# Optimization experiments

Hardware: AMD Instinct MI355X
Metric: run time of the kernel (lower is better)

## Reference

```python
"""One inference step of a hybrid diffusion / flow-matching backbone (2 layers).

Every layer: adaLN-modulated RMSNorm -> ONE combined input projection whose columns are
partitioned among four parallel head groups (each 256 wide):
  A multi-head latent attention (low-rank KV latent + decoupled 2-D axial rotary key),
  B bidirectional RG-LRU (centred width-4 depthwise conv, block-diagonal gates, one scan per direction),
  C multi-scale centred pooling mixer (windows 2/4/8/16, mean minus self, per-group linear, per-channel scale),
  D differential attention (two softmax maps per head, learned lambda, per-head RMSNorm),
concatenated -> ONE output projection -> gated residual; then adaLN-modulated RMSNorm ->
SwiGLU FFN -> gated residual. Final RMSNorm.

Context tokens are an un-noised prefix sharing all weights, modulated by c_ctx, reading only
context. Latent tokens (grid row = t // GRID_W, col = t % GRID_W) read all context + all latent.

Inputs:
  x_prompt (BATCH, SEQ, D_MODEL)            context tokens of new requests (group i)
  x_sample (DEC_BATCH, DEC_SEQ, D_MODEL)    noisy latent tokens (group ii)
  cache_mla_ckv   (DEC_BATCH, DEPTH, PAST_LEN, MLA_KV_RANK)       normalised KV latent of context
  cache_mla_krope (DEC_BATCH, DEPTH, PAST_LEN, MLA_ROPE)          decoupled key (no position) of context
  cache_diff_k    (DEC_BATCH, DEPTH, PAST_LEN, DIFF_HEADS, 2, DIFF_DIM)
  cache_diff_v    (DEC_BATCH, DEPTH, PAST_LEN, DIFF_HEADS, 2*DIFF_DIM)
  state_lru       (DEC_BATCH, DEPTH, 2, LRU_WIDTH)                final context scan state [fwd, bwd]
  c (DEC_BATCH, D_MODEL), c_ctx (D_MODEL,), then weights stacked over DEPTH.
Returns (y_prompt, y_sample, new_mla_ckv, new_mla_krope, new_diff_k, new_diff_v, new_state_lru):
  y_prompt (BATCH, SEQ, D_MODEL), y_sample (DEC_BATCH, DEC_SEQ, D_MODEL),
  new_mla_ckv (BATCH, DEPTH, SEQ, MLA_KV_RANK), new_mla_krope (BATCH, DEPTH, SEQ, MLA_ROPE),
  new_diff_k (BATCH, DEPTH, SEQ, DIFF_HEADS, 2, DIFF_DIM), new_diff_v (BATCH, DEPTH, SEQ, DIFF_HEADS, 2*DIFF_DIM),
  new_state_lru (BATCH, DEPTH, 2, LRU_WIDTH).
"""
import math
import jax, jax.numpy as jnp
from jax import lax

D_MODEL = 1024
BATCH = 16
SEQ = 256
DEPTH = 2
DEC_BATCH = 8
DEC_SEQ = 4096
PAST_LEN = 512

GRID_W = 64
MIX_WIDTH = D_MODEL
GROUP_WIDTH = MIX_WIDTH // 4
MLA_HEADS = 4
MLA_NOPE = 64
MLA_ROPE = 32
MLA_V = 64
MLA_Q_RANK = 192
MLA_KV_RANK = 128
LRU_WIDTH = GROUP_WIDTH
LRU_BLOCKS = 4
LRU_CONV = 4
LRU_C = 8.0
POOL_WINDOWS = (2, 4, 8, 16)
POOL_CH = GROUP_WIDTH // len(POOL_WINDOWS)
DIFF_HEADS = 4
DIFF_DIM = GROUP_WIDTH // (2 * DIFF_HEADS)
FF_HIDDEN = -(-8 * D_MODEL // (3 * 256)) * 256
ROPE_BASE = 10000.0
Q_BLOCK = 128
EPS = 1e-6
MLA_IN = MLA_Q_RANK + MLA_KV_RANK + MLA_ROPE
LRU_IN = 2 * LRU_WIDTH
POOL_IN = GROUP_WIDTH
DIFF_QK = DIFF_HEADS * 2 * DIFF_DIM
DIFF_IN = 2 * DIFF_QK + DIFF_HEADS * 2 * DIFF_DIM
IN_COLS = MLA_IN + LRU_IN + POOL_IN + DIFF_IN


def _rms(x, g):
    xf = x.astype(jnp.float32)
    y = xf * lax.rsqrt(jnp.mean(xf * xf, axis=-1, keepdims=True) + EPS)
    return (y * g.astype(jnp.float32)).astype(x.dtype)


def _axial_rope(n, rot_dim):
    rows = n // GRID_W
    row = jnp.repeat(jnp.arange(rows), GRID_W).astype(jnp.float32)
    col = jnp.tile(jnp.arange(GRID_W), rows).astype(jnp.float32)
    quarter = rot_dim // 4
    inv = ROPE_BASE ** (-jnp.arange(quarter, dtype=jnp.float32) / quarter)
    ang = jnp.concatenate([row[:, None] * inv, col[:, None] * inv], axis=-1)
    return jnp.cos(ang), jnp.sin(ang)


def _rope(x, cs):
    cos, sin = cs
    half = x.shape[-1] // 2
    shape = (1, x.shape[1]) + (1,) * (x.ndim - 3) + (half,)
    c = cos.reshape(shape).astype(x.dtype)
    s = sin.reshape(shape).astype(x.dtype)
    x1, x2 = x[..., :half], x[..., half:]
    return jnp.concatenate([x1 * c - x2 * s, x1 * s + x2 * c], axis=-1)


def _blockwise(q, fn):
    B, N = q.shape[:2]
    blk = min(Q_BLOCK, N)
    nb = N // blk
    qb = jnp.moveaxis(q.reshape((B, nb, blk) + q.shape[2:]), 1, 0)
    out = lax.map(fn, qb)
    out = jnp.moveaxis(out, 0, 1)
    return out.reshape((B, N) + out.shape[3:])


def _softmax_attention(q, k, v, scale):
    def blk(qb):
        s = jnp.einsum('bqhe,bkhe->bhqk', qb, k).astype(jnp.float32) * scale
        p = jax.nn.softmax(s, axis=-1).astype(v.dtype)
        return jnp.einsum('bhqk,bkhf->bqhf', p, v)
    return _blockwise(q, blk)


def _mla(u, lp, rope_cs, ctx):
    B, N, _ = u.shape
    c_q = u[..., :MLA_Q_RANK]
    c_kv = u[..., MLA_Q_RANK:MLA_Q_RANK + MLA_KV_RANK]
    k_r = u[..., MLA_Q_RANK + MLA_KV_RANK:]
    q = (_rms(c_q, lp['mla_q_norm_g']) @ lp['mla_w_uq']).reshape(B, N, MLA_HEADS, MLA_NOPE + MLA_ROPE)
    q_nope, q_rope = q[..., :MLA_NOPE], q[..., MLA_NOPE:]
    kv_lat = _rms(c_kv, lp['mla_kv_norm_g'])
    if ctx is None:
        lat_all, kr_all = kv_lat, k_r
    else:
        q_rope = _rope(q_rope, rope_cs)
        lat_all = jnp.concatenate([ctx[0], kv_lat], axis=1)
        kr_all = jnp.concatenate([ctx[1], _rope(k_r, rope_cs)], axis=1)
    K = lat_all.shape[1]
    kv = (lat_all @ lp['mla_w_ukv']).reshape(B, K, MLA_HEADS, MLA_NOPE + MLA_V)
    k = jnp.concatenate([kv[..., :MLA_NOPE],
                         jnp.broadcast_to(kr_all[:, :, None, :], (B, K, MLA_HEADS, MLA_ROPE))], axis=-1)
    v = kv[..., MLA_NOPE:]
    qf = jnp.concatenate([q_nope, q_rope], axis=-1)
    o = _softmax_attention(qf, k, v, 1.0 / math.sqrt(MLA_NOPE + MLA_ROPE))
    return o.reshape(B, N, MLA_HEADS * MLA_V), (kv_lat, k_r)


def _conv_centred(x, w, b):
    N = x.shape[1]
    xp = jnp.pad(x, ((0, 0), (1, LRU_CONV - 2), (0, 0)))
    y = b
    for j in range(LRU_CONV):
        y = y + xp[:, j:j + N] * w[j]
    return y


def _lin_combine(e1, e2):
    a1, b1 = e1
    a2, b2 = e2
    return a1 * a2, a2 * b1 + b2


def _rglru(u, lp, h0):
    B, N, _ = u.shape
    xb, gb = u[..., :LRU_WIDTH], u[..., LRU_WIDTH:]
    xc = _conv_centred(xb, lp['lru_conv_w'], lp['lru_conv_b'])
    xg = xc.reshape(B, N, LRU_BLOCKS, LRU_WIDTH // LRU_BLOCKS)

    def gate(w, bias):
        z = jnp.einsum('bngc,zgce->zbnge', xg, w).reshape(2, B, N, LRU_WIDTH) + bias[:, None, None, :]
        return jax.nn.sigmoid(z.astype(jnp.float32))

    r = gate(lp['lru_w_r'], lp['lru_b_r'])
    i = gate(lp['lru_w_i'], lp['lru_b_i'])
    log_a = -LRU_C * r * jax.nn.softplus(-lp['lru_lambda'].astype(jnp.float32))[:, None, None, :]
    a = jnp.exp(log_a)
    bt = jnp.sqrt(1.0 - jnp.exp(2.0 * log_a)) * i * xc.astype(jnp.float32)[None]
    a = jnp.stack([a[0], jnp.flip(a[1], axis=1)])
    bt = jnp.stack([bt[0], jnp.flip(bt[1], axis=1)])
    if h0 is not None:
        bt = bt.at[:, :, 0].add(a[:, :, 0] * jnp.moveaxis(h0, 1, 0).astype(jnp.float32))
    _, h = lax.associative_scan(_lin_combine, (a, bt), axis=2)
    y = (h[0] + jnp.flip(h[1], axis=1)).astype(u.dtype) * jax.nn.gelu(gb)
    final = jnp.moveaxis(h[:, :, -1], 0, 1).astype(u.dtype) if h0 is None else None
    return y, final


def _pool(u, lp):
    B, N, _ = u.shape
    uf = u.astype(jnp.float32)
    cs = jnp.concatenate([jnp.zeros((B, 1, POOL_IN), jnp.float32), jnp.cumsum(uf, axis=1)], axis=1)
    t = jnp.arange(N)
    outs = []
    for g, w in enumerate(POOL_WINDOWS):
        lo = jnp.clip(t - w // 2, 0, N)
        hi = jnp.clip(t + w // 2, 0, N)
        seg = cs[:, :, g * POOL_CH:(g + 1) * POOL_CH]
        mean = (seg[:, hi] - seg[:, lo]) / (hi - lo).astype(jnp.float32)[None, :, None]
        outs.append(mean - uf[..., g * POOL_CH:(g + 1) * POOL_CH])
    d = jnp.stack(outs, axis=2).astype(u.dtype)
    y = jnp.einsum('bngc,gce->bnge', d, lp['pool_w']).reshape(B, N, POOL_IN)
    return y * lp['pool_scale']


def _diff(u, lp, layer_idx, rope_cs, ctx):
    B, N, _ = u.shape
    q = u[..., :DIFF_QK].reshape(B, N, DIFF_HEADS, 2, DIFF_DIM)
    k = u[..., DIFF_QK:2 * DIFF_QK].reshape(B, N, DIFF_HEADS, 2, DIFF_DIM)
    v = u[..., 2 * DIFF_QK:].reshape(B, N, DIFF_HEADS, 2 * DIFF_DIM)
    if ctx is None:
        k_all, v_all = k, v
    else:
        q = _rope(q, rope_cs)
        k_all = jnp.concatenate([ctx[0], _rope(k, rope_cs)], axis=1)
        v_all = jnp.concatenate([ctx[1], v], axis=1)
    lam_init = 0.8 - 0.6 * math.exp(-0.3 * layer_idx)
    lv = lp['diff_lambda'].astype(jnp.float32)
    lam = jnp.exp(jnp.sum(lv[0] * lv[1])) - jnp.exp(jnp.sum(lv[2] * lv[3])) + lam_init
    scale = 1.0 / math.sqrt(DIFF_DIM)

    def blk(qb):
        s = jnp.einsum('bqhce,bkhce->bhcqk', qb, k_all).astype(jnp.float32) * scale
        p = jax.nn.softmax(s, axis=-1)
        att = (p[:, :, 0] - lam * p[:, :, 1]).astype(v_all.dtype)
        return jnp.einsum('bhqk,bkhf->bqhf', att, v_all)

    o = _blockwise(q, blk)
    o = _rms(o, lp['diff_norm_g']) * (1.0 - lam_init)
    return o.reshape(B, N, DIFF_HEADS * 2 * DIFF_DIM), (k, v)


def _layer(x, cond, lp, layer_idx, rope_mla, rope_diff, ctx):
    mod = (jax.nn.silu(cond) @ lp['w_ada'] + lp['b_ada'])[:, None, :]
    sh1, sc1, g1, sh2, sc2, g2 = jnp.split(mod, 6, axis=-1)
    h = _rms(x, lp['norm1_g']) * (1.0 + sc1) + sh1
    u = h @ lp['w_in']
    o1 = MLA_IN
    o2 = o1 + LRU_IN
    o3 = o2 + POOL_IN
    y_mla, (ckv, kr) = _mla(u[..., :o1], lp, rope_mla, None if ctx is None else ctx[0:2])
    y_lru, st = _rglru(u[..., o1:o2], lp, None if ctx is None else ctx[4])
    y_pool = _pool(u[..., o2:o3], lp)
    y_diff, (dk, dv) = _diff(u[..., o3:], lp, layer_idx, rope_diff, None if ctx is None else ctx[2:4])
    mix = jnp.concatenate([y_mla, y_lru, y_pool, y_diff], axis=-1) @ lp['w_out']
    x = x + g1 * mix
    h = _rms(x, lp['norm2_g']) * (1.0 + sc2) + sh2
    gu = h @ lp['w_gu']
    x = x + g2 * ((jax.nn.silu(gu[..., :FF_HIDDEN]) * gu[..., FF_HIDDEN:]) @ lp['w_down'])
    return x, (ckv, kr, dk, dv, st)


def setup_inputs(seed: int = 0) -> dict:
    key = jax.random.key(seed)
    ks = list(jax.random.split(key, 40))

    def nrm(idx, shape, s=1.0):
        return jax.random.normal(ks[idx], shape, jnp.float32) * s

    a_c = jax.random.uniform(ks[30], (DEPTH, 2, LRU_WIDTH), jnp.float32, minval=0.9, maxval=0.999)
    a0 = a_c ** (1.0 / LRU_C)
    lru_lambda = jnp.log(a0) - jnp.log1p(-a0)
    return {
        'x_prompt': nrm(0, (BATCH, SEQ, D_MODEL)),
        'x_sample': nrm(1, (DEC_BATCH, DEC_SEQ, D_MODEL)),
        'cache_mla_ckv': nrm(2, (DEC_BATCH, DEPTH, PAST_LEN, MLA_KV_RANK)),
        'cache_mla_krope': nrm(3, (DEC_BATCH, DEPTH, PAST_LEN, MLA_ROPE)),
        'cache_diff_k': nrm(4, (DEC_BATCH, DEPTH, PAST_LEN, DIFF_HEADS, 2, DIFF_DIM)),
        'cache_diff_v': nrm(5, (DEC_BATCH, DEPTH, PAST_LEN, DIFF_HEADS, 2 * DIFF_DIM)),
        'state_lru': nrm(6, (DEC_BATCH, DEPTH, 2, LRU_WIDTH), 0.5),
        'c': nrm(7, (DEC_BATCH, D_MODEL)),
        'c_ctx': nrm(8, (D_MODEL,)),
        'w_ada': nrm(9, (DEPTH, D_MODEL, 6 * D_MODEL), 0.5 * D_MODEL ** -0.5),
        'b_ada': nrm(10, (DEPTH, 6 * D_MODEL), 0.01),
        'norm1_g': 1.0 + nrm(11, (DEPTH, D_MODEL), 0.01),
        'norm2_g': 1.0 + nrm(12, (DEPTH, D_MODEL), 0.01),
        'w_in': nrm(13, (DEPTH, D_MODEL, IN_COLS), D_MODEL ** -0.5),
        'mla_q_norm_g': 1.0 + nrm(14, (DEPTH, MLA_Q_RANK), 0.01),
        'mla_w_uq': nrm(15, (DEPTH, MLA_Q_RANK, MLA_HEADS * (MLA_NOPE + MLA_ROPE)), MLA_Q_RANK ** -0.5),
        'mla_kv_norm_g': 1.0 + nrm(16, (DEPTH, MLA_KV_RANK), 0.01),
        'mla_w_ukv': nrm(17, (DEPTH, MLA_KV_RANK, MLA_HEADS * (MLA_NOPE + MLA_V)), MLA_KV_RANK ** -0.5),
        'lru_conv_w': nrm(18, (DEPTH, LRU_CONV, LRU_WIDTH), LRU_CONV ** -0.5),
        'lru_conv_b': nrm(19, (DEPTH, LRU_WIDTH), 0.01),
        'lru_w_r': nrm(20, (DEPTH, 2, LRU_BLOCKS, LRU_WIDTH // LRU_BLOCKS, LRU_WIDTH // LRU_BLOCKS), (LRU_WIDTH // LRU_BLOCKS) ** -0.5),
        'lru_b_r': nrm(21, (DEPTH, 2, LRU_WIDTH), 0.01),
        'lru_w_i': nrm(22, (DEPTH, 2, LRU_BLOCKS, LRU_WIDTH // LRU_BLOCKS, LRU_WIDTH // LRU_BLOCKS), (LRU_WIDTH // LRU_BLOCKS) ** -0.5),
        'lru_b_i': nrm(23, (DEPTH, 2, LRU_WIDTH), 0.01),
        'lru_lambda': lru_lambda,
        'pool_w': nrm(24, (DEPTH, len(POOL_WINDOWS), POOL_CH, POOL_CH), POOL_CH ** -0.5),
        'pool_scale': 1.0 + nrm(25, (DEPTH, POOL_IN), 0.1),
        'diff_lambda': nrm(26, (DEPTH, 4, DIFF_DIM), 0.1),
        'diff_norm_g': 1.0 + nrm(27, (DEPTH, 2 * DIFF_DIM), 0.01),
        'w_out': nrm(28, (DEPTH, MIX_WIDTH, D_MODEL), MIX_WIDTH ** -0.5),
        'w_gu': nrm(29, (DEPTH, D_MODEL, 2 * FF_HIDDEN), D_MODEL ** -0.5),
        'w_down': nrm(31, (DEPTH, FF_HIDDEN, D_MODEL), FF_HIDDEN ** -0.5),
        'final_norm_g': 1.0 + nrm(32, (D_MODEL,), 0.01),
    }


def reference(x_prompt, x_sample, cache_mla_ckv, cache_mla_krope, cache_diff_k, cache_diff_v, state_lru,
              c, c_ctx, w_ada, b_ada, norm1_g, norm2_g, w_in, mla_q_norm_g, mla_w_uq, mla_kv_norm_g,
              mla_w_ukv, lru_conv_w, lru_conv_b, lru_w_r, lru_b_r, lru_w_i, lru_b_i, lru_lambda, pool_w,
              pool_scale, diff_lambda, diff_norm_g, w_out, w_gu, w_down, final_norm_g):
    stacked = {
        'w_ada': w_ada, 'b_ada': b_ada, 'norm1_g': norm1_g, 'norm2_g': norm2_g, 'w_in': w_in,
        'mla_q_norm_g': mla_q_norm_g, 'mla_w_uq': mla_w_uq, 'mla_kv_norm_g': mla_kv_norm_g,
        'mla_w_ukv': mla_w_ukv, 'lru_conv_w': lru_conv_w, 'lru_conv_b': lru_conv_b,
        'lru_w_r': lru_w_r, 'lru_b_r': lru_b_r, 'lru_w_i': lru_w_i, 'lru_b_i': lru_b_i,
        'lru_lambda': lru_lambda, 'pool_w': pool_w, 'pool_scale': pool_scale,
        'diff_lambda': diff_lambda, 'diff_norm_g': diff_norm_g, 'w_out': w_out,
        'w_gu': w_gu, 'w_down': w_down,
    }
    n_lat = x_sample.shape[1]
    rope_mla = _axial_rope(n_lat, MLA_ROPE)
    rope_diff = _axial_rope(n_lat, DIFF_DIM)
    cond_ctx = c_ctx[None, :]
    xp, xs = x_prompt, x_sample
    ckv_l, kr_l, dk_l, dv_l, st_l = [], [], [], [], []
    for l in range(DEPTH):
        lp = {name: arr[l] for name, arr in stacked.items()}
        xp, (ckv, kr, dk, dv, st) = _layer(xp, cond_ctx, lp, l, None, None, None)
        ckv_l.append(ckv)
        kr_l.append(kr)
        dk_l.append(dk)
        dv_l.append(dv)
        st_l.append(st)
        ctx = (cache_mla_ckv[:, l], cache_mla_krope[:, l], cache_diff_k[:, l], cache_diff_v[:, l], state_lru[:, l])
        xs, _ = _layer(xs, c, lp, l, rope_mla, rope_diff, ctx)
    y_prompt = _rms(xp, final_norm_g)
    y_sample = _rms(xs, final_norm_g)
    new_mla_ckv = jnp.stack(ckv_l, axis=1)
    new_mla_krope = jnp.stack(kr_l, axis=1)
    new_diff_k = jnp.stack(dk_l, axis=1)
    new_diff_v = jnp.stack(dv_l, axis=1)
    new_state_lru = jnp.stack(st_l, axis=1)
    return (y_prompt, y_sample, new_mla_ckv, new_mla_krope, new_diff_k, new_diff_v, new_state_lru)
```

## Files before the change

kernel.hip:

```cpp
#include <hip/hip_runtime.h>
#include <hip/hip_cooperative_groups.h>
#include <cstdio>
namespace cg = cooperative_groups;

#define DI __device__ __forceinline__
typedef unsigned short bf16_t;
typedef short bf16x8 __attribute__((ext_vector_type(8)));
typedef short s16x4 __attribute__((ext_vector_type(4)));
typedef float f32x4 __attribute__((ext_vector_type(4)));
typedef float f32x16 __attribute__((ext_vector_type(16)));
typedef unsigned u32x4 __attribute__((ext_vector_type(4)));
typedef unsigned u32x2 __attribute__((ext_vector_type(2)));
typedef __bf16 bf2_t __attribute__((ext_vector_type(2)));

constexpr int T = 36864, TCTX = 4096, TK = 40960, DM = 1024, NU = 2048, FF = 2816;
constexpr int NTILE = 576;
constexpr float EPS = 1e-6f;
constexpr int LDS_BYTES = 131072;

constexpr size_t OFF_WIN = 0;
constexpr size_t OFF_WOUT = OFF_WIN + (size_t)2 * 2048 * 1024 * 2;
constexpr size_t OFF_WGU = OFF_WOUT + (size_t)2 * 1024 * 1024 * 2;
constexpr size_t OFF_WD = OFF_WGU + (size_t)2 * 5632 * 1024 * 2;
constexpr size_t OFF_WUQ = OFF_WD + (size_t)2 * 1024 * 2816 * 2;
constexpr size_t OFF_WUKV = OFF_WUQ + (size_t)2 * 384 * 192 * 2;
constexpr size_t OFF_WLRU = OFF_WUKV + (size_t)2 * 512 * 128 * 2;
constexpr size_t OFF_WPOOL = OFF_WLRU + (size_t)2 * 4 * 256 * 64 * 2;
constexpr size_t OFF_MOD = OFF_WPOOL + (size_t)2 * 4 * 64 * 64 * 2;
constexpr size_t OFF_ROPE = OFF_MOD + (size_t)2 * 9 * 6144 * 4;
constexpr size_t OFF_AGG = OFF_ROPE + (size_t)4096 * 16 * 4 * 2;
constexpr size_t OFF_H = OFF_AGG + (size_t)2 * 2 * NTILE * 256 * 4;
constexpr size_t OFF_U = OFF_H + (size_t)T * 1024 * 2;
constexpr size_t OFF_QM = OFF_U + (size_t)T * NU * 2;
constexpr size_t OFF_QD = OFF_QM + (size_t)T * 384 * 2;
constexpr size_t OFF_KM = OFF_QD + (size_t)T * 256 * 2;
constexpr size_t OFF_VT = OFF_KM + (size_t)4 * TK * 96 * 2;
constexpr size_t OFF_KD = OFF_VT + (size_t)4 * 64 * TK * 2;
constexpr size_t OFF_VDT = OFF_KD + (size_t)8 * TK * 32 * 2;
constexpr size_t WS_END = OFF_VDT + (size_t)4 * 64 * TK * 2;
constexpr size_t OFF_ACT = OFF_U;
static_assert(OFF_ACT + (size_t)T * FF * 2 <= WS_END, "act alias");

constexpr size_t OUT_CKV = (size_t)T * 1024;
constexpr size_t OUT_KR = OUT_CKV + (size_t)16 * 2 * 256 * 128;
constexpr size_t OUT_DK = OUT_KR + (size_t)16 * 2 * 256 * 32;
constexpr size_t OUT_DV = OUT_DK + (size_t)16 * 2 * 256 * 256;
constexpr size_t OUT_ST = OUT_DV + (size_t)16 * 2 * 256 * 256;

struct Params {
    const float* in[33];
    float* out;
    unsigned char* ws;
    int ph_lo, ph_hi;
};
typedef const Params __attribute__((address_space(4)))* PP;

DI int ltid() { int t = threadIdx.x; asm volatile("" : "+v"(t)); return t; }
DI unsigned pk_bf16(float lo, float hi) { bf2_t v = {(__bf16)lo, (__bf16)hi}; return __builtin_bit_cast(unsigned, v); }
DI float bflo(unsigned u) { return __uint_as_float(u << 16); }
DI float bfhi(unsigned u) { return __uint_as_float(u & 0xffff0000u); }
DI float bf2f(bf16_t v) { return __uint_as_float(((unsigned)v) << 16); }
DI u32x2 pk4(f32x4 v) { u32x2 o; o.x = pk_bf16(v.x, v.y); o.y = pk_bf16(v.z, v.w); return o; }
DI float fast_rcp(float x) { return __builtin_amdgcn_rcpf(x); }
DI float sigmoidf_(float x) { return fast_rcp(1.0f + __expf(-x)); }
DI float siluf_(float x) { return x * sigmoidf_(x); }
DI float gelu_tanh(float x) { float u = 1.5957691216057308f * (x + 0.044715f * x * x * x); return x * sigmoidf_(u); }
#define MFMA16(a, b, c) __builtin_amdgcn_mfma_f32_16x16x32_bf16((a), (b), (c), 0, 0, 0)
#define MFMA32(a, b, c) __builtin_amdgcn_mfma_f32_32x32x16_bf16((a), (b), (c), 0, 0, 0)

struct TileInfo { int row0, is_lat, b, n0, krow0, seq_first, seq_nt, seqlen; };
DI TileInfo tile_info(int tt) {
    TileInfo ti; ti.row0 = tt * 64;
    if (tt < 64) { ti.is_lat = 0; ti.b = tt >> 2; ti.n0 = (tt & 3) * 64; ti.krow0 = ti.row0; ti.seq_first = tt & ~3; ti.seq_nt = 4; ti.seqlen = 256; }
    else { int r = tt - 64; ti.is_lat = 1; ti.b = r >> 6; ti.n0 = (r & 63) * 64; ti.krow0 = 4096 + ti.b * 4608 + 512 + ti.n0; ti.seq_first = 64 + (r & ~63); ti.seq_nt = 64; ti.seqlen = 4096; }
    return ti;
}

DI void tr_tile(const float* __restrict__ src, int ld_src, bf16_t* __restrict__ dst, int ld_dst, int k0, int n0, int mode, float* sm) {
    const int tid = ltid();
    {
        const int n = tid & 63, kk = tid >> 6; const int np = n0 + n; int col = np; bool z = false;
        if (mode == 1) { z = np >= 1888; if (z) col = 0; }
        else if (mode == 2) { const int tile = np >> 8, w = np & 255; col = (w < 128) ? tile * 128 + w : 2816 + tile * 128 + (w - 128); }
#pragma unroll
        for (int i = 0; i < 8; ++i) { const int k = kk + 8 * i; float v = src[(size_t)(k0 + k) * ld_src + col]; sm[n * 65 + k] = z ? 0.f : v; }
    }
    __syncthreads();
    {
        const int n = tid >> 3, kc = (tid & 7) * 8; const float* s = sm + n * 65 + kc;
        u32x4 o; o.x = pk_bf16(s[0], s[1]); o.y = pk_bf16(s[2], s[3]); o.z = pk_bf16(s[4], s[5]); o.w = pk_bf16(s[6], s[7]);
        const int drow = (mode == 3) ? ((n >> 4) * 32 + (n & 15)) : (n0 + n);
        *(u32x4*)(dst + (size_t)drow * ld_dst + k0 + kc) = o;
    }
    __syncthreads();
}

DI void p0_transpose_item(PP p, int idx, float* sm) {
    unsigned char* ws = p->ws;
    const int l = idx / 2934; int r = idx % 2934;
    const float* src; bf16_t* dst; int ld_src, ld_dst, nkt, mode = 0;
    if (r < 512) { src = p->in[13] + (size_t)l * 1024 * 1888; ld_src = 1888; dst = (bf16_t*)(ws + OFF_WIN) + (size_t)l * 2048 * 1024; ld_dst = 1024; nkt = 16; mode = 1; }
    else if ((r -= 512) < 256) { src = p->in[29] + (size_t)l * 1024 * 1024; ld_src = 1024; dst = (bf16_t*)(ws + OFF_WOUT) + (size_t)l * 1024 * 1024; ld_dst = 1024; nkt = 16; }
    else if ((r -= 256) < 1408) { src = p->in[30] + (size_t)l * 1024 * 5632; ld_src = 5632; dst = (bf16_t*)(ws + OFF_WGU) + (size_t)l * 5632 * 1024; ld_dst = 1024; nkt = 16; mode = 2; }
    else if ((r -= 1408) < 704) { src = p->in[31] + (size_t)l * 2816 * 1024; ld_src = 1024; dst = (bf16_t*)(ws + OFF_WD) + (size_t)l * 1024 * 2816; ld_dst = 2816; nkt = 44; }
    else if ((r -= 704) < 18) { src = p->in[15] + (size_t)l * 192 * 384; ld_src = 384; dst = (bf16_t*)(ws + OFF_WUQ) + (size_t)l * 384 * 192; ld_dst = 192; nkt = 3; }
    else if ((r -= 18) < 16) { src = p->in[17] + (size_t)l * 128 * 512; ld_src = 512; dst = (bf16_t*)(ws + OFF_WUKV) + (size_t)l * 512 * 128; ld_dst = 128; nkt = 2; }
    else if ((r -= 16) < 16) {
        const int type = r >> 3, z = (r >> 2) & 1, g = r & 3;
        src = (type ? p->in[22] : p->in[20]) + (size_t)((l * 2 + z) * 4 + g) * 4096; ld_src = 64;
        dst = (bf16_t*)(ws + OFF_WLRU) + ((size_t)(l * 4 + g) * 256 + z * 128 + type * 16) * 64; ld_dst = 64; nkt = 1; mode = 3; r = 0;
    } else { r -= 16; src = p->in[25] + (size_t)(l * 4 + r) * 4096; ld_src = 64; dst = (bf16_t*)(ws + OFF_WPOOL) + (size_t)(l * 4 + r) * 4096; ld_dst = 64; nkt = 1; r = 0; }
    const int kt = r % nkt, nt = r / nkt;
    tr_tile(src, ld_src, dst, ld_dst, kt * 64, nt * 64, mode, sm);
}

DI void p0_phase(PP p, unsigned char* smraw) {
    const int tid = ltid(), lane = tid & 63, wave = tid >> 6;
    float* cond = (float*)smraw;
    float* red = cond + 9216;
    float* smt = red + 4608;
    const int G = gridDim.x, bx = blockIdx.x;
    if (bx < 192) {
        for (int i = tid; i < 9216; i += 512) { const int r = i >> 10, k = i & 1023; float v = (r == 0) ? p->in[8][k] : p->in[7][(r - 1) * 1024 + k]; cond[i] = siluf_(v); }
        __syncthreads();
        for (int idx = bx; idx < 192; idx += G) {
            const int l = idx / 96, cgp = idx % 96; const int col = cgp * 64 + lane;
            const float* W = p->in[9] + (size_t)l * 1024 * 6144 + col;
            float acc[9];
#pragma unroll
            for (int r = 0; r < 9; ++r) acc[r] = 0.f;
            for (int k = wave * 128; k < wave * 128 + 128; k += 4) {
                const float w0 = W[(size_t)k * 6144], w1 = W[(size_t)(k + 1) * 6144], w2 = W[(size_t)(k + 2) * 6144], w3 = W[(size_t)(k + 3) * 6144];
#pragma unroll
                for (int r = 0; r < 9; ++r) { const f32x4 c = *(const f32x4*)(cond + r * 1024 + k); acc[r] += c.x * w0 + c.y * w1 + c.z * w2 + c.w * w3; }
            }
#pragma unroll
            for (int r = 0; r < 9; ++r) red[(wave * 9 + r) * 64 + lane] = acc[r];
            __syncthreads();
            float* MOD = (float*)(p->ws + OFF_MOD);
            for (int i = tid; i < 576; i += 512) {
                const int r = i >> 6, ln = i & 63; float s = 0.f;
#pragma unroll
                for (int w = 0; w < 8; ++w) s += red[(w * 9 + r) * 64 + ln];
                MOD[(size_t)(l * 9 + r) * 6144 + cgp * 64 + ln] = s + p->in[10][l * 6144 + cgp * 64 + ln];
            }
            __syncthreads();
        }
    }
    {
        float* RC = (float*)(p->ws + OFF_ROPE); float* RS = RC + 65536;
        for (int i = bx * 512 + tid; i < 65536; i += G * 512) {
            const int n = i >> 4, pp = i & 15; const int pos = (pp < 8) ? (n >> 6) : (n & 63); const int q = pp & 7;
            const float inv = exp2f(-(float)q * (13.287712379549449f / 8.0f));
            const float ang = (float)pos * inv;
            double rev = (double)ang * 0.15915494309189535; rev -= floor(rev);
            const float rv = (float)rev;
            RC[i] = __builtin_amdgcn_cosf(rv); RS[i] = __builtin_amdgcn_sinf(rv);
        }
    }
    for (int idx = bx; idx < 2 * 2934; idx += G) p0_transpose_item(p, idx, smt);
}

DI float wave_sum(float v) {
    v += __shfl_xor(v, 32); v += __shfl_xor(v, 16); v += __shfl_xor(v, 8); v += __shfl_xor(v, 4); v += __shfl_xor(v, 2); v += __shfl_xor(v, 1);
    return v;
}
DI void norm_phase(const float* xa, const float* xb  , bf16_t* hout, const float* g, const float* mod, int sh_off, int sc_off) {
    const int tid = ltid(), lane = tid & 63, wave = tid >> 6;
    for (int item = blockIdx.x; item < NTILE; item += gridDim.x) {
        const int row0 = item * 64 + wave * 8; const int ci = row0 < TCTX ? 0 : 1 + ((row0 - TCTX) >> 12);
        f32x4 gs[4], sh[4];
#pragma unroll
        for (int j = 0; j < 4; ++j) {
            const int col = lane * 4 + 256 * j; const f32x4 gv = *(const f32x4*)(g + col); const f32x4 sc = *(const f32x4*)(mod + ci * 6144 + sc_off + col);
            gs[j] = gv * (1.0f + sc); sh[j] = *(const f32x4*)(mod + ci * 6144 + sh_off + col);
        }
        for (int r = 0; r < 8; ++r) {
            const int row = row0 + r; const float* xr = (row < TCTX ? xa : xb) + (size_t)row * 1024;
            f32x4 v[4]; float ss = 0.f;
#pragma unroll
            for (int j = 0; j < 4; ++j) { v[j] = *(const f32x4*)(xr + lane * 4 + 256 * j); ss += v[j].x * v[j].x + v[j].y * v[j].y + v[j].z * v[j].z + v[j].w * v[j].w; }
            ss = wave_sum(ss);
            const float rstd = rsqrtf(ss * (1.0f / 1024.0f) + EPS);
#pragma unroll
            for (int j = 0; j < 4; ++j) { const f32x4 o = v[j] * rstd * gs[j] + sh[j]; *(u32x2*)(hout + (size_t)row * 1024 + lane * 4 + 256 * j) = pk4(o); }
        }
    }
}
DI void final_norm_phase(float* x, const float* g) {
    const int tid = ltid(), lane = tid & 63, wave = tid >> 6;
    for (int item = blockIdx.x; item < NTILE; item += gridDim.x) {
        const int row0 = item * 64 + wave * 8;
        f32x4 gs[4];
#pragma unroll
        for (int j = 0; j < 4; ++j) gs[j] = *(const f32x4*)(g + lane * 4 + 256 * j);
        for (int r = 0; r < 8; ++r) {
            float* xr = x + (size_t)(row0 + r) * 1024;
            f32x4 v[4]; float ss = 0.f;
#pragma unroll
            for (int j = 0; j < 4; ++j) { v[j] = *(const f32x4*)(xr + lane * 4 + 256 * j); ss += v[j].x * v[j].x + v[j].y * v[j].y + v[j].z * v[j].z + v[j].w * v[j].w; }
            ss = wave_sum(ss);
            const float rstd = rsqrtf(ss * (1.0f / 1024.0f) + EPS);
#pragma unroll
            for (int j = 0; j < 4; ++j) *(f32x4*)(xr + lane * 4 + 256 * j) = v[j] * rstd * gs[j];
        }
    }
}

constexpr int G_BK = 64, G_HALF = 128, G_HT = G_HALF * G_BK;
DI void stage_rc(int b, int& R, int& C) { const int st = b / 1024, sb = b % 1024, swz = sb ^ (((sb >> 9) & 1) << 5); R = (st >> 1) * 16 + swz / 64; C = (st & 1) * 32 + (swz % 64) / 2; }
DI int lds_byte(int r, int c) { const int st = (r >> 4) * 2 + (c >> 5), rr = r & 15, cc = c & 31, ob = rr * 64 + cc * 2; return st * 1024 + (ob ^ (((ob >> 9) & 1) << 5)); }

template <class Epi>
DI void gemm_tile(const bf16_t* __restrict__ A, const bf16_t* __restrict__ Bt, const int K, const int brow, const int bcol, bf16_t* shm, const Epi& E) {
#define SA(b, h) (shm + ((b) * 2 + (h)) * G_HT)
#define SB(b, h) (shm + (4 + (b) * 2 + (h)) * G_HT)
#define STAGE(P, BASE, br, kt) do { const int _so = ((br) * K + (kt) * G_BK) * 2; \
    __builtin_amdgcn_raw_ptr_buffer_load_lds(rs##BASE, (__attribute__((address_space(3))) void*)((char*)(P) + tid * 16), 16, voff0, _so, 0, 0); \
    __builtin_amdgcn_raw_ptr_buffer_load_lds(rs##BASE, (__attribute__((address_space(3))) void*)((char*)(P) + tid * 16 + 8192), 16, voff1, _so, 0, 0); } while (0)
#define LDA(dst, b, h) for (int m = 0; m < 4; ++m) for (int k = 0; k < 2; ++k) \
    dst[m][k] = *reinterpret_cast<const bf16x8*>((char*)SA(b, h) + lds_byte(wr * 64 + m * 16 + fr, k * 32 + fq * 8))
#define LDB(dst, b, h) for (int n = 0; n < 2; ++n) for (int k = 0; k < 2; ++k) \
    dst[n][k] = *reinterpret_cast<const bf16x8*>((char*)SB(b, h) + lds_byte(wc * 32 + n * 16 + fr, k * 32 + fq * 8))
#define MMA(ai, bj, At_, Bt_) do { __builtin_amdgcn_s_setprio(1); \
    for (int m = 0; m < 4; ++m) for (int n = 0; n < 2; ++n) for (int k = 0; k < 2; ++k) \
      acc[ai][bj][m][n] = MFMA16(Bt_[n][k], At_[m][k], acc[ai][bj][m][n]); \
    __builtin_amdgcn_s_setprio(0); } while (0)
#define WAIT_V(n) asm volatile("s_waitcnt vmcnt(" #n ")" ::: "memory")
#define WAIT_L(n) asm volatile("s_waitcnt lgkmcnt(" #n ")" ::: "memory")
#define BAR __builtin_amdgcn_s_barrier()
#define SCHED __builtin_amdgcn_sched_barrier(0)
    const int tid = ltid();
    const int wid = tid >> 6, lane = tid & 63, wr = wid >> 2, wc = wid & 3, fr = lane & 15, fq = lane >> 4;
    const __amdgpu_buffer_rsrc_t rsA = __builtin_amdgcn_make_buffer_rsrc((void*)A, 0, 0xffffffff, 0x00020000);
    const __amdgpu_buffer_rsrc_t rsBt = __builtin_amdgcn_make_buffer_rsrc((void*)Bt, 0, 0xffffffff, 0x00020000);
    unsigned voff0, voff1;
    { int r_, c_; stage_rc(tid * 16, r_, c_); voff0 = (unsigned)(r_ * K + c_) * 2u; stage_rc(tid * 16 + 8192, r_, c_); voff1 = (unsigned)(r_ * K + c_) * 2u; }
    f32x4 acc[2][2][4][2] = {};
    bf16x8 At[4][2], B0[2][2], B1[2][2];
    const int nt = K / G_BK;
    STAGE(SB(0, 0), Bt, bcol, 0); STAGE(SA(0, 0), A, brow, 0);
    STAGE(SB(0, 1), Bt, bcol + G_HALF, 0); STAGE(SA(0, 1), A, brow + G_HALF, 0);
    if (wr == 1) BAR;
    WAIT_V(4); BAR;
    STAGE(SB(1, 0), Bt, bcol, 1); STAGE(SA(1, 0), A, brow, 1); STAGE(SB(1, 1), Bt, bcol + G_HALF, 1);
    WAIT_V(6); BAR;
    for (int t = 0; t < nt - 2; t += 2) {
        LDB(B0, 0, 0); SCHED; LDA(At, 0, 0); STAGE(SA(1, 1), A, brow + G_HALF, t + 1);
        WAIT_L(8); BAR; WAIT_L(0); MMA(0, 0, At, B0); BAR; SCHED;
        LDB(B1, 0, 1); STAGE(SB(0, 0), Bt, bcol, t + 2);
        BAR; WAIT_L(0); MMA(0, 1, At, B1); BAR;
        LDA(At, 0, 1); STAGE(SA(0, 0), A, brow, t + 2);
        BAR; WAIT_L(0); MMA(1, 0, At, B0); BAR; SCHED;
        STAGE(SB(0, 1), Bt, bcol + G_HALF, t + 2);
        WAIT_V(6); BAR; MMA(1, 1, At, B1); BAR;
        LDB(B0, 1, 0); SCHED; LDA(At, 1, 0); STAGE(SA(0, 1), A, brow + G_HALF, t + 2);
        WAIT_L(8); BAR; WAIT_L(0); MMA(0, 0, At, B0); BAR; SCHED;
        LDB(B1, 1, 1); STAGE(SB(1, 0), Bt, bcol, t + 3);
        BAR; WAIT_L(0); MMA(0, 1, At, B1); BAR;
        LDA(At, 1, 1); STAGE(SA(1, 0), A, brow, t + 3);
        BAR; WAIT_L(0); MMA(1, 0, At, B0); BAR; SCHED;
        STAGE(SB(1, 1), Bt, bcol + G_HALF, t + 3);
        WAIT_V(6); BAR; MMA(1, 1, At, B1); BAR;
    }
    { LDB(B0, 0, 0); LDA(At, 0, 0); STAGE(SA(1, 1), A, brow + G_HALF, nt - 1);
      BAR; WAIT_L(0); MMA(0, 0, At, B0); BAR;
      LDB(B1, 0, 1); BAR; WAIT_L(0); MMA(0, 1, At, B1); BAR;
      LDA(At, 0, 1); WAIT_V(4); BAR; WAIT_L(0); MMA(1, 0, At, B0); MMA(1, 1, At, B1); BAR; }
    { LDB(B0, 1, 0); LDA(At, 1, 0); WAIT_V(2); BAR; WAIT_L(0); MMA(0, 0, At, B0); BAR;
      LDB(B1, 1, 1); WAIT_V(0); BAR; WAIT_L(0); MMA(0, 1, At, B1); BAR;
      LDA(At, 1, 1); BAR; WAIT_L(0); MMA(1, 0, At, B0); MMA(1, 1, At, B1); BAR; }
    if (wr == 0) BAR;
    E(acc, brow, bcol, wr, wc, fr, fq);
    __syncthreads();
#undef SA
#undef SB
#undef STAGE
#undef LDA
#undef LDB
#undef MMA
}

template <class Epi>
DI void gemm_phase(const bf16_t* A, const bf16_t* Bt, int N, int K, bf16_t* shm, const Epi& E) {
    const int nM = T / 256, nN = N / 256, nwg = nM * nN;
    for (int i = blockIdx.x; i < nwg; i += gridDim.x) {
        int wgid = i; { const int q = nwg / 8, r = nwg % 8, xcd = wgid % 8, off = wgid / 8; wgid = (xcd < r ? xcd * (q + 1) : r * (q + 1) + (xcd - r) * q) + off; }
        const int nig = 8 * nN, gid = wgid / nig, fm = gid * 8, gsz = min(nM - fm, 8);
        const int pm = fm + ((wgid % nig) % gsz), pn = (wgid % nig) / gsz;
        gemm_tile(A, Bt, K, pm * 256, pn * 256, shm, E);
    }
}

struct EpiU {
    bf16_t* U;
    DI void operator()(const f32x4 (&acc)[2][2][4][2], int brow, int bcol, int wr, int wc, int fr, int fq) const {
#pragma unroll
        for (int ai = 0; ai < 2; ++ai)
#pragma unroll
            for (int m = 0; m < 4; ++m) {
                bf16_t* rp = U + (size_t)(brow + ai * 128 + wr * 64 + m * 16 + fr) * NU + bcol + wc * 32 + fq * 4;
#pragma unroll
                for (int bj = 0; bj < 2; ++bj)
#pragma unroll
                    for (int n = 0; n < 2; ++n) *(u32x2*)(rp + bj * 128 + n * 16) = pk4(acc[ai][bj][m][n]);
            }
    }
};
struct EpiRes {
    const float* xa; const float* xb; float* xout; const float* gate;
    DI void operator()(const f32x4 (&acc)[2][2][4][2], int brow, int bcol, int wr, int wc, int fr, int fq) const {
        const int ci = brow < TCTX ? 0 : 1 + ((brow - TCTX) >> 12);
        const float* xin = brow < TCTX ? xa : xb;
        const int col0 = bcol + wc * 32 + fq * 4;
        f32x4 gv[2][2];
#pragma unroll
        for (int bj = 0; bj < 2; ++bj)
#pragma unroll
            for (int n = 0; n < 2; ++n) gv[bj][n] = *(const f32x4*)(gate + ci * 6144 + col0 + bj * 128 + n * 16);
#pragma unroll
        for (int ai = 0; ai < 2; ++ai)
#pragma unroll
            for (int m = 0; m < 4; ++m) {
                const size_t ro = (size_t)(brow + ai * 128 + wr * 64 + m * 16 + fr) * 1024 + col0;
#pragma unroll
                for (int bj = 0; bj < 2; ++bj)
#pragma unroll
                    for (int n = 0; n < 2; ++n) { const f32x4 xv = *(const f32x4*)(xin + ro + bj * 128 + n * 16); *(f32x4*)(xout + ro + bj * 128 + n * 16) = xv + gv[bj][n] * acc[ai][bj][m][n]; }
            }
    }
};
struct EpiSwiGLU {
    bf16_t* ACT;
    DI void operator()(const f32x4 (&acc)[2][2][4][2], int brow, int bcol, int wr, int wc, int fr, int fq) const {
        const int col0 = (bcol >> 1) + wc * 32 + fq * 4;
#pragma unroll
        for (int ai = 0; ai < 2; ++ai)
#pragma unroll
            for (int m = 0; m < 4; ++m) {
                bf16_t* rp = ACT + (size_t)(brow + ai * 128 + wr * 64 + m * 16 + fr) * FF + col0;
#pragma unroll
                for (int n = 0; n < 2; ++n) {
                    const f32x4 gt = acc[ai][0][m][n], up = acc[ai][1][m][n]; f32x4 o;
                    o.x = siluf_(gt.x) * up.x; o.y = siluf_(gt.y) * up.y; o.z = siluf_(gt.z) * up.z; o.w = siluf_(gt.w) * up.w;
                    *(u32x2*)(rp + n * 16) = pk4(o);
                }
            }
    }
};

DI void prep_mla(PP p, int l, int kind, int idx, unsigned char* sm) {
    unsigned char* ws = p->ws;
    bf16_t* Aq = (bf16_t*)sm;
    bf16_t* Al = (bf16_t*)(sm + 64 * 400);
    const bf16_t* U = (const bf16_t*)(ws + OFF_U);
    bf16_t* Km = (bf16_t*)(ws + OFF_KM); bf16_t* Vt = (bf16_t*)(ws + OFF_VT); bf16_t* Qm = (bf16_t*)(ws + OFF_QM);
    const float* RC = (const float*)(ws + OFF_ROPE); const float* RS = RC + 65536;
    const int tid = ltid(), lane = tid & 63, wave = tid >> 6, fr = lane & 15, fq = lane >> 4;
    const int t = tid >> 3, sub = tid & 7;
    int krow0, is_lat = 1, n0 = 0, row0 = 0, b;
    if (kind == 0) { const TileInfo ti = tile_info(idx); krow0 = ti.krow0; is_lat = ti.is_lat; n0 = ti.n0; row0 = ti.row0; b = ti.b; }
    else { b = idx >> 3; krow0 = 4096 + b * 4608 + (idx & 7) * 64; }
    __syncthreads();
    if (kind == 0) {
        const bf16_t* urow = U + (size_t)(row0 + t) * NU;
        {
            u32x4 q[3]; float v[24]; float ss = 0.f;
#pragma unroll
            for (int i = 0; i < 3; ++i) q[i] = *(const u32x4*)(urow + sub * 24 + i * 8);
#pragma unroll
            for (int i = 0; i < 3; ++i) { v[i * 8 + 0] = bflo(q[i].x); v[i * 8 + 1] = bfhi(q[i].x); v[i * 8 + 2] = bflo(q[i].y); v[i * 8 + 3] = bfhi(q[i].y); v[i * 8 + 4] = bflo(q[i].z); v[i * 8 + 5] = bfhi(q[i].z); v[i * 8 + 6] = bflo(q[i].w); v[i * 8 + 7] = bfhi(q[i].w); }
#pragma unroll
            for (int i = 0; i < 24; ++i) ss += v[i] * v[i];
            ss += __shfl_xor(ss, 1); ss += __shfl_xor(ss, 2); ss += __shfl_xor(ss, 4);
            const float rstd = rsqrtf(ss * (1.0f / 192.0f) + EPS);
            const float* gq = p->in[14] + l * 192 + sub * 24;
#pragma unroll
            for (int i = 0; i < 3; ++i) {
                u32x4 o; o.x = pk_bf16(v[i * 8] * rstd * gq[i * 8], v[i * 8 + 1] * rstd * gq[i * 8 + 1]); o.y = pk_bf16(v[i * 8 + 2] * rstd * gq[i * 8 + 2], v[i * 8 + 3] * rstd * gq[i * 8 + 3]);
                o.z = pk_bf16(v[i * 8 + 4] * rstd * gq[i * 8 + 4], v[i * 8 + 5] * rstd * gq[i * 8 + 5]); o.w = pk_bf16(v[i * 8 + 6] * rstd * gq[i * 8 + 6], v[i * 8 + 7] * rstd * gq[i * 8 + 7]);
                *(u32x4*)(Aq + t * 200 + sub * 24 + i * 8) = o;
            }
        }
        {
            u32x4 q[2]; float v[16]; float ss = 0.f;
#pragma unroll
            for (int i = 0; i < 2; ++i) q[i] = *(const u32x4*)(urow + 192 + sub * 16 + i * 8);
#pragma unroll
            for (int i = 0; i < 2; ++i) { v[i * 8 + 0] = bflo(q[i].x); v[i * 8 + 1] = bfhi(q[i].x); v[i * 8 + 2] = bflo(q[i].y); v[i * 8 + 3] = bfhi(q[i].y); v[i * 8 + 4] = bflo(q[i].z); v[i * 8 + 5] = bfhi(q[i].z); v[i * 8 + 6] = bflo(q[i].w); v[i * 8 + 7] = bfhi(q[i].w); }
#pragma unroll
            for (int i = 0; i < 16; ++i) ss += v[i] * v[i];
            ss += __shfl_xor(ss, 1); ss += __shfl_xor(ss, 2); ss += __shfl_xor(ss, 4);
            const float rstd = rsqrtf(ss * (1.0f / 128.0f) + EPS);
            const float* gk = p->in[16] + l * 128 + sub * 16;
#pragma unroll
            for (int i = 0; i < 16; ++i) v[i] = v[i] * rstd * gk[i];
#pragma unroll
            for (int i = 0; i < 2; ++i) {
                u32x4 o; o.x = pk_bf16(v[i * 8], v[i * 8 + 1]); o.y = pk_bf16(v[i * 8 + 2], v[i * 8 + 3]); o.z = pk_bf16(v[i * 8 + 4], v[i * 8 + 5]); o.w = pk_bf16(v[i * 8 + 6], v[i * 8 + 7]);
                *(u32x4*)(Al + t * 136 + sub * 16 + i * 8) = o;
            }
            if (!is_lat) {
                float* o = p->out + OUT_CKV + ((size_t)(b * 2 + l) * 256 + n0 + t) * 128 + sub * 16;
#pragma unroll
                for (int i = 0; i < 4; ++i) *(f32x4*)(o + i * 4) = (f32x4){v[i * 4], v[i * 4 + 1], v[i * 4 + 2], v[i * 4 + 3]};
            }
        }
        {
            const unsigned a = *(const unsigned*)(urow + 320 + 2 * sub), bb = *(const unsigned*)(urow + 336 + 2 * sub);
            float x1a = bflo(a), x1b = bfhi(a), x2a = bflo(bb), x2b = bfhi(bb);
            if (!is_lat) {
                float* o = p->out + OUT_KR + ((size_t)(b * 2 + l) * 256 + n0 + t) * 32;
                o[2 * sub] = x1a; o[2 * sub + 1] = x1b; o[16 + 2 * sub] = x2a; o[17 + 2 * sub] = x2b;
            } else {
                const int n = n0 + t; const float c0 = RC[n * 16 + 2 * sub], c1 = RC[n * 16 + 2 * sub + 1], s0 = RS[n * 16 + 2 * sub], s1 = RS[n * 16 + 2 * sub + 1];
                const float y1a = x1a * c0 - x2a * s0, y2a = x1a * s0 + x2a * c0, y1b = x1b * c1 - x2b * s1, y2b = x1b * s1 + x2b * c1;
                x1a = y1a; x2a = y2a; x1b = y1b; x2b = y2b;
            }
            const unsigned o1 = pk_bf16(x1a, x1b), o2 = pk_bf16(x2a, x2b);
#pragma unroll
            for (int h = 0; h < 4; ++h) { bf16_t* d = Km + ((size_t)h * TK + krow0 + t) * 96 + 64 + 2 * sub; *(unsigned*)d = o1; *(unsigned*)(d + 16) = o2; }
        }
    } else {
        const int j = (idx & 7) * 64 + t;
        const float* src = p->in[2] + (((size_t)b * 2 + l) * 512 + j) * 128 + sub * 16;
#pragma unroll
        for (int i = 0; i < 2; ++i) {
            const f32x4 a = *(const f32x4*)(src + i * 8), c = *(const f32x4*)(src + i * 8 + 4);
            u32x4 o; o.x = pk_bf16(a.x, a.y); o.y = pk_bf16(a.z, a.w); o.z = pk_bf16(c.x, c.y); o.w = pk_bf16(c.z, c.w);
            *(u32x4*)(Al + t * 136 + sub * 16 + i * 8) = o;
        }
        const f32x4 kr = *(const f32x4*)(p->in[3] + (((size_t)b * 2 + l) * 512 + j) * 32 + sub * 4);
        const u32x2 o = pk4(kr);
#pragma unroll
        for (int h = 0; h < 4; ++h) *(u32x2*)(Km + ((size_t)h * TK + krow0 + t) * 96 + 64 + sub * 4) = o;
    }
    __syncthreads();
    if (kind == 0) {
        f32x4 acc[4][3] = {};
        const bf16_t* Wq = (const bf16_t*)(ws + OFF_WUQ) + (size_t)l * 384 * 192;
#pragma unroll
        for (int ks = 0; ks < 6; ++ks) {
            bf16x8 bfr[3];
#pragma unroll
            for (int nt = 0; nt < 3; ++nt) bfr[nt] = *(const bf16x8*)(Wq + (size_t)(48 * wave + nt * 16 + fr) * 192 + ks * 32 + fq * 8);
#pragma unroll
            for (int m = 0; m < 4; ++m) {
                const bf16x8 a = *(const bf16x8*)(Aq + (m * 16 + fr) * 200 + ks * 32 + fq * 8);
#pragma unroll
                for (int nt = 0; nt < 3; ++nt) acc[m][nt] = MFMA16(bfr[nt], a, acc[m][nt]);
            }
        }
        const float qs = 0.10206207261596575f * 1.4426950408889634f;
#pragma unroll
        for (int m = 0; m < 4; ++m) {
            const int tok = m * 16 + fr;
            if (is_lat && (wave & 1)) {
                const int n = n0 + tok; const f32x4 c = *(const f32x4*)(RC + n * 16 + 4 * fq), s = *(const f32x4*)(RS + n * 16 + 4 * fq);
                const f32x4 x1 = acc[m][1], x2 = acc[m][2];
                acc[m][1] = x1 * c - x2 * s; acc[m][2] = x1 * s + x2 * c;
            }
#pragma unroll
            for (int nt = 0; nt < 3; ++nt) *(u32x2*)(Qm + (size_t)(row0 + tok) * 384 + 48 * wave + nt * 16 + 4 * fq) = pk4(acc[m][nt] * qs);
        }
    }
    {
        f32x4 acc[4][4] = {};
        const bf16_t* Wkv = (const bf16_t*)(ws + OFF_WUKV) + (size_t)l * 512 * 128;
        const int head = wave >> 1; const bool isv = wave & 1;
#pragma unroll
        for (int ks = 0; ks < 4; ++ks) {
            bf16x8 bfr[4];
#pragma unroll
            for (int nt = 0; nt < 4; ++nt) bfr[nt] = *(const bf16x8*)(Wkv + (size_t)(64 * wave + nt * 16 + fr) * 128 + ks * 32 + fq * 8);
#pragma unroll
            for (int m = 0; m < 4; ++m) {
                const bf16x8 a = *(const bf16x8*)(Al + (m * 16 + fr) * 136 + ks * 32 + fq * 8);
                if (!isv) {
#pragma unroll
                    for (int nt = 0; nt < 4; ++nt) acc[m][nt] = MFMA16(bfr[nt], a, acc[m][nt]);
                } else {
#pragma unroll
                    for (int nt = 0; nt < 4; ++nt) acc[m][nt] = MFMA16(a, bfr[nt], acc[m][nt]);
                }
            }
        }
        if (!isv) {
#pragma unroll
            for (int m = 0; m < 4; ++m)
#pragma unroll
                for (int nt = 0; nt < 4; ++nt) *(u32x2*)(Km + ((size_t)head * TK + krow0 + m * 16 + fr) * 96 + nt * 16 + 4 * fq) = pk4(acc[m][nt]);
        } else {
#pragma unroll
            for (int m = 0; m < 4; ++m)
#pragma unroll
                for (int nt = 0; nt < 4; ++nt) *(u32x2*)(Vt + ((size_t)head * 64 + nt * 16 + fr) * TK + krow0 + m * 16 + fq * 4) = pk4(acc[m][nt]);
        }
    }
}

DI void prep_diff(PP p, int l, int kind, int idx, unsigned char* sm) {
    unsigned char* ws = p->ws;
    bf16_t* Vs = (bf16_t*)sm;
    const bf16_t* U = (const bf16_t*)(ws + OFF_U);
    bf16_t* Qd = (bf16_t*)(ws + OFF_QD); bf16_t* Kd = (bf16_t*)(ws + OFF_KD); bf16_t* Vdt = (bf16_t*)(ws + OFF_VDT);
    const float* RC = (const float*)(ws + OFF_ROPE); const float* RS = RC + 65536;
    const int tid = ltid();
    int krow0, is_lat = 1, n0 = 0, row0 = 0, b;
    if (kind == 0) { const TileInfo ti = tile_info(idx); krow0 = ti.krow0; is_lat = ti.is_lat; n0 = ti.n0; row0 = ti.row0; b = ti.b; }
    else { b = idx >> 3; krow0 = 4096 + b * 4608 + (idx & 7) * 64; }
    __syncthreads();
    if (kind == 0) {
        for (int it = 0; it < 2; ++it) {
            const int id = tid + 512 * it; const int t = id >> 4, ch = id & 15;
            const bf16_t* src = U + (size_t)(row0 + t) * NU + 1120 + ch * 32;
            u32x4 r[4]; float x[32];
#pragma unroll
            for (int i = 0; i < 4; ++i) r[i] = *(const u32x4*)(src + i * 8);
#pragma unroll
            for (int i = 0; i < 4; ++i) { x[i * 8 + 0] = bflo(r[i].x); x[i * 8 + 1] = bfhi(r[i].x); x[i * 8 + 2] = bflo(r[i].y); x[i * 8 + 3] = bfhi(r[i].y); x[i * 8 + 4] = bflo(r[i].z); x[i * 8 + 5] = bfhi(r[i].z); x[i * 8 + 6] = bflo(r[i].w); x[i * 8 + 7] = bfhi(r[i].w); }
            if (!is_lat && ch >= 8) {
                float* o = p->out + OUT_DK + ((size_t)(b * 2 + l) * 256 + n0 + t) * 256 + (ch - 8) * 32;
#pragma unroll
                for (int i = 0; i < 8; ++i) *(f32x4*)(o + i * 4) = (f32x4){x[i * 4], x[i * 4 + 1], x[i * 4 + 2], x[i * 4 + 3]};
            }
            if (is_lat) {
                const int n = n0 + t;
#pragma unroll
                for (int i = 0; i < 4; ++i) {
                    const f32x4 c = *(const f32x4*)(RC + n * 16 + i * 4), s = *(const f32x4*)(RS + n * 16 + i * 4);
#pragma unroll
                    for (int j = 0; j < 4; ++j) { const float x1 = x[i * 4 + j], x2 = x[16 + i * 4 + j]; x[i * 4 + j] = x1 * c[j] - x2 * s[j]; x[16 + i * 4 + j] = x1 * s[j] + x2 * c[j]; }
                }
            }
            const float sc = (ch < 8) ? 0.17677669529663687f * 1.4426950408889634f : 1.0f;
            bf16_t* dst = (ch < 8) ? Qd + (size_t)(row0 + t) * 256 + ch * 32 : Kd + ((size_t)(ch - 8) * TK + krow0 + t) * 32;
#pragma unroll
            for (int i = 0; i < 4; ++i) {
                u32x4 o; o.x = pk_bf16(x[i * 8] * sc, x[i * 8 + 1] * sc); o.y = pk_bf16(x[i * 8 + 2] * sc, x[i * 8 + 3] * sc); o.z = pk_bf16(x[i * 8 + 4] * sc, x[i * 8 + 5] * sc); o.w = pk_bf16(x[i * 8 + 6] * sc, x[i * 8 + 7] * sc);
                *(u32x4*)(dst + i * 8) = o;
            }
        }
#pragma unroll
        for (int it = 0; it < 4; ++it) {
            const int id = tid + 512 * it; const int t = id >> 5, cc = id & 31;
            const u32x4 v = *(const u32x4*)(U + (size_t)(row0 + t) * NU + 1632 + cc * 8);
            *(u32x4*)(Vs + t * 264 + cc * 8) = v;
            if (!is_lat) {
                float* o = p->out + OUT_DV + ((size_t)(b * 2 + l) * 256 + n0 + t) * 256 + cc * 8;
                *(f32x4*)o = (f32x4){bflo(v.x), bfhi(v.x), bflo(v.y), bfhi(v.y)}; *(f32x4*)(o + 4) = (f32x4){bflo(v.z), bfhi(v.z), bflo(v.w), bfhi(v.w)};
            }
        }
    } else {
        const int j0 = (idx & 7) * 64;
        {
            const int t = tid >> 3, hc = tid & 7;
            const float* src = p->in[4] + (((size_t)b * 2 + l) * 512 + j0 + t) * 256 + hc * 32;
            bf16_t* dst = Kd + ((size_t)hc * TK + krow0 + t) * 32;
#pragma unroll
            for (int i = 0; i < 4; ++i) {
                const f32x4 a = *(const f32x4*)(src + i * 8), c = *(const f32x4*)(src + i * 8 + 4);
                u32x4 o; o.x = pk_bf16(a.x, a.y); o.y = pk_bf16(a.z, a.w); o.z = pk_bf16(c.x, c.y); o.w = pk_bf16(c.z, c.w);
                *(u32x4*)(dst + i * 8) = o;
            }
        }
#pragma unroll
        for (int it = 0; it < 8; ++it) {
            const int id = tid + 512 * it; const int t = id >> 6, c4 = id & 63;
            const f32x4 a = *(const f32x4*)(p->in[5] + (((size_t)b * 2 + l) * 512 + j0 + t) * 256 + c4 * 4);
            *(u32x2*)(Vs + t * 264 + c4 * 4) = pk4(a);
        }
    }
    __syncthreads();
    {
        const int c = tid & 255, th = tid >> 8;
        const bf16_t* vs = Vs + c + (th * 32) * 264;
        unsigned w[16];
#pragma unroll
        for (int j = 0; j < 16; ++j) w[j] = (unsigned)vs[(2 * j) * 264] | ((unsigned)vs[(2 * j + 1) * 264] << 16);
        bf16_t* dst = Vdt + ((size_t)(c >> 6) * 64 + (c & 63)) * TK + krow0 + th * 32;
#pragma unroll
        for (int i = 0; i < 4; ++i) *(u32x4*)(dst + i * 8) = (u32x4){w[i * 4], w[i * 4 + 1], w[i * 4 + 2], w[i * 4 + 3]};
    }
}

DI void prep_pool(PP p, int l, int tt, unsigned char* sm) {
    unsigned char* ws = p->ws;
    bf16_t* Ps = (bf16_t*)sm;
    bf16_t* Dd = (bf16_t*)(sm + 40960);
    const bf16_t* U = (const bf16_t*)(ws + OFF_U);
    bf16_t* MIX = (bf16_t*)(ws + OFF_H);
    const int tid = ltid(), lane = tid & 63, wave = tid >> 6, fr = lane & 15, fq = lane >> 4;
    const TileInfo ti = tile_info(tt);
    __syncthreads();
#pragma unroll
    for (int it = 0; it < 5; ++it) {
        const int id = tid + 512 * it; const int j = id >> 5, cc = id & 31; const int pos = ti.n0 - 8 + j;
        u32x4 v = {0u, 0u, 0u, 0u};
        if (pos >= 0 && pos < ti.seqlen) v = *(const u32x4*)(U + (size_t)(ti.row0 - 8 + j) * NU + 864 + cc * 8);
        *(u32x4*)(Ps + j * 256 + cc * 8) = v;
    }
    __syncthreads();
    {
        const int c = tid & 255, th = tid >> 8, g = c >> 6, half = 1 << g;
        float s = 0.f;
        for (int j = -half; j < half; ++j) s += bf2f(Ps[(th * 32 + 8 + j) * 256 + c]);
        for (int q = 0; q < 32; ++q) {
            const int t = th * 32 + q, pos = ti.n0 + t;
            const int lo = max(pos - half, 0), hi = min(pos + half, ti.seqlen);
            const float self = bf2f(Ps[(t + 8) * 256 + c]);
            const float d = s / (float)(hi - lo) - self;
            Dd[t * 264 + c] = (bf16_t)(pk_bf16(d, d) & 0xffffu);
            s += bf2f(Ps[(t + 8 + half) * 256 + c]) - bf2f(Ps[(t + 8 - half) * 256 + c]);
        }
    }
    __syncthreads();
    {
        const int g = wave >> 1, ntb = (wave & 1) * 2;
        f32x4 acc[4][2] = {};
        const bf16_t* Wp = (const bf16_t*)(ws + OFF_WPOOL) + (size_t)(l * 4 + g) * 4096;
#pragma unroll
        for (int ks = 0; ks < 2; ++ks) {
            bf16x8 bfr[2];
#pragma unroll
            for (int nt = 0; nt < 2; ++nt) bfr[nt] = *(const bf16x8*)(Wp + ((ntb + nt) * 16 + fr) * 64 + ks * 32 + fq * 8);
#pragma unroll
            for (int m = 0; m < 4; ++m) {
                const bf16x8 a = *(const bf16x8*)(Dd + (m * 16 + fr) * 264 + g * 64 + ks * 32 + fq * 8);
#pragma unroll
                for (int nt = 0; nt < 2; ++nt) acc[m][nt] = MFMA16(bfr[nt], a, acc[m][nt]);
            }
        }
#pragma unroll
        for (int nt = 0; nt < 2; ++nt) {
            const int e = (ntb + nt) * 16 + 4 * fq; const f32x4 sc = *(const f32x4*)(p->in[26] + l * 256 + g * 64 + e);
#pragma unroll
            for (int m = 0; m < 4; ++m) *(u32x2*)(MIX + (size_t)(ti.row0 + m * 16 + fr) * 1024 + 512 + g * 64 + e) = pk4(acc[m][nt] * sc);
        }
    }
}

DI void lru_item(PP p, int l, int tt, int g, int pass, unsigned char* sm) {
    unsigned char* ws = p->ws;
    float* Xb = (float*)sm;
    float* Xc = (float*)(sm + 17408);
    bf16_t* Xcb = (bf16_t*)(sm + 33792);
    float* As = (float*)(sm + 43008);
    float* Bs = (float*)(sm + 75776);
    const bf16_t* U = (const bf16_t*)(ws + OFF_U);
    bf16_t* MIX = (bf16_t*)(ws + OFF_H);
    float* AGGA = (float*)(ws + OFF_AGG); float* AGGB = AGGA + (size_t)2 * NTILE * 256;
    const int tid = ltid(), lane = tid & 63, wave = tid >> 6, fr = lane & 15, fq = lane >> 4;
    const TileInfo ti = tile_info(tt);
    __syncthreads();
    for (int id = tid; id < 536; id += 512) {
        const int j = id >> 3, cc = id & 7; const int pos = ti.n0 - 1 + j;
        f32x4 a = {0.f, 0.f, 0.f, 0.f}, c = {0.f, 0.f, 0.f, 0.f};
        if (pos >= 0 && pos < ti.seqlen) {
            const u32x4 r = *(const u32x4*)(U + (size_t)(ti.row0 - 1 + j) * NU + 352 + g * 64 + cc * 8);
            a = (f32x4){bflo(r.x), bfhi(r.x), bflo(r.y), bfhi(r.y)}; c = (f32x4){bflo(r.z), bfhi(r.z), bflo(r.w), bfhi(r.w)};
        }
        *(f32x4*)(Xb + j * 64 + cc * 8) = a; *(f32x4*)(Xb + j * 64 + cc * 8 + 4) = c;
    }
    __syncthreads();
    {
        const int e = tid & 63, tq = tid >> 6; const float* cw = p->in[18] + (size_t)l * 4 * 256 + g * 64 + e;
        const float w0 = cw[0], w1 = cw[256], w2 = cw[512], w3 = cw[768], bias = p->in[19][l * 256 + g * 64 + e];
#pragma unroll
        for (int i = 0; i < 8; ++i) {
            const int t = tq * 8 + i;
            const float xc = bias + w0 * Xb[t * 64 + e] + w1 * Xb[(t + 1) * 64 + e] + w2 * Xb[(t + 2) * 64 + e] + w3 * Xb[(t + 3) * 64 + e];
            Xc[t * 64 + e] = xc; Xcb[t * 72 + e] = (bf16_t)(pk_bf16(xc, xc) & 0xffffu);
        }
    }
    __syncthreads();
    {
        const int z = wave >> 2, eb = wave & 3;
        const bf16_t* Wl = (const bf16_t*)(ws + OFF_WLRU) + ((size_t)(l * 4 + g) * 256 + z * 128 + eb * 32) * 64;
        f32x4 acc[4][2] = {};
#pragma unroll
        for (int ks = 0; ks < 2; ++ks) {
            bf16x8 bfr[2];
#pragma unroll
            for (int ty = 0; ty < 2; ++ty) bfr[ty] = *(const bf16x8*)(Wl + (ty * 16 + fr) * 64 + ks * 32 + fq * 8);
#pragma unroll
            for (int m = 0; m < 4; ++m) {
                const bf16x8 a = *(const bf16x8*)(Xcb + (m * 16 + fr) * 72 + ks * 32 + fq * 8);
#pragma unroll
                for (int ty = 0; ty < 2; ++ty) acc[m][ty] = MFMA16(bfr[ty], a, acc[m][ty]);
            }
        }
        const int ch0 = g * 64 + eb * 16 + 4 * fq;
        const f32x4 br = *(const f32x4*)(p->in[21] + (l * 2 + z) * 256 + ch0), bi = *(const f32x4*)(p->in[23] + (l * 2 + z) * 256 + ch0);
        const f32x4 lam = *(const f32x4*)(p->in[24] + (l * 2 + z) * 256 + ch0);
        f32x4 lac;
#pragma unroll
        for (int j = 0; j < 4; ++j) lac[j] = -8.0f * log1pf(expf(-lam[j]));
#pragma unroll
        for (int m = 0; m < 4; ++m) {
            const int t = m * 16 + fr; const f32x4 xcv = *(const f32x4*)(Xc + t * 64 + eb * 16 + 4 * fq);
            f32x4 av, bv;
#pragma unroll
            for (int j = 0; j < 4; ++j) {
                const float r = sigmoidf_(acc[m][0][j] + br[j]), ii = sigmoidf_(acc[m][1][j] + bi[j]);
                const float la = lac[j] * r; av[j] = __expf(la); bv[j] = sqrtf(fmaxf(-expm1f(2.0f * la), 0.f)) * ii * xcv[j];
            }
            *(f32x4*)(As + (z * 64 + t) * 64 + eb * 16 + 4 * fq) = av; *(f32x4*)(Bs + (z * 64 + t) * 64 + eb * 16 + 4 * fq) = bv;
        }
    }
    __syncthreads();
    if (tid < 128) {
        const int z = tid >> 6, e = tid & 63, ch = g * 64 + e;
        const float* a_ = As + z * 4096 + e; float* b_ = Bs + z * 4096 + e;
        if (pass == 1) {
            float h = 0.f, P = 1.f;
            if (z == 0) { for (int t = 0; t < 64; ++t) { const float a = a_[t * 64]; h = a * h + b_[t * 64]; P *= a; } }
            else { for (int t = 63; t >= 0; --t) { const float a = a_[t * 64]; h = a * h + b_[t * 64]; P *= a; } }
            AGGA[((size_t)z * NTILE + tt) * 256 + ch] = P; AGGB[((size_t)z * NTILE + tt) * 256 + ch] = h;
        } else {
            float h = ti.is_lat ? p->in[6][(size_t)((ti.b * 2 + l) * 2 + z) * 256 + ch] : 0.f;
            if (z == 0) {
                for (int i = ti.seq_first; i < tt; ++i) h = AGGA[((size_t)i) * 256 + ch] * h + AGGB[((size_t)i) * 256 + ch];
                for (int t = 0; t < 64; ++t) { h = a_[t * 64] * h + b_[t * 64]; b_[t * 64] = h; }
                if (!ti.is_lat && tt == ti.seq_first + ti.seq_nt - 1) p->out[OUT_ST + (size_t)((ti.b * 2 + l) * 2 + 0) * 256 + ch] = h;
            } else {
                for (int i = ti.seq_first + ti.seq_nt - 1; i > tt; --i) h = AGGA[((size_t)NTILE + i) * 256 + ch] * h + AGGB[((size_t)NTILE + i) * 256 + ch];
                for (int t = 63; t >= 0; --t) { h = a_[t * 64] * h + b_[t * 64]; b_[t * 64] = h; }
                if (!ti.is_lat && tt == ti.seq_first) p->out[OUT_ST + (size_t)((ti.b * 2 + l) * 2 + 1) * 256 + ch] = h;
            }
        }
    }
    if (pass == 2) {
        __syncthreads();
        const int t = tid >> 3, e0 = (tid & 7) * 8;
        const u32x4 gb = *(const u32x4*)(U + (size_t)(ti.row0 + t) * NU + 608 + g * 64 + e0);
        const f32x4 hf0 = *(const f32x4*)(Bs + t * 64 + e0), hf1 = *(const f32x4*)(Bs + t * 64 + e0 + 4);
        const f32x4 hb0 = *(const f32x4*)(Bs + 4096 + t * 64 + e0), hb1 = *(const f32x4*)(Bs + 4096 + t * 64 + e0 + 4);
        u32x4 o;
        o.x = pk_bf16((hf0.x + hb0.x) * gelu_tanh(bflo(gb.x)), (hf0.y + hb0.y) * gelu_tanh(bfhi(gb.x)));
        o.y = pk_bf16((hf0.z + hb0.z) * gelu_tanh(bflo(gb.y)), (hf0.w + hb0.w) * gelu_tanh(bfhi(gb.y)));
        o.z = pk_bf16((hf1.x + hb1.x) * gelu_tanh(bflo(gb.z)), (hf1.y + hb1.y) * gelu_tanh(bfhi(gb.z)));
        o.w = pk_bf16((hf1.z + hb1.z) * gelu_tanh(bflo(gb.w)), (hf1.w + hb1.w) * gelu_tanh(bfhi(gb.w)));
        *(u32x4*)(MIX + (size_t)(ti.row0 + t) * 1024 + 256 + g * 64 + e0) = o;
    }
}

DI bf16x8 pack8(const f32x16& x, int s) {
    u32x4 pk;
    if (s == 0) { pk.x = pk_bf16(x[0], x[1]); pk.y = pk_bf16(x[2], x[3]); pk.z = pk_bf16(x[4], x[5]); pk.w = pk_bf16(x[6], x[7]); }
    else { pk.x = pk_bf16(x[8], x[9]); pk.y = pk_bf16(x[10], x[11]); pk.z = pk_bf16(x[12], x[13]); pk.w = pk_bf16(x[14], x[15]); }
    return __builtin_bit_cast(bf16x8, pk);
}
constexpr int ATT_BUF = 22016, ATT_VOFF = 13312;
template <int DQK>
DI void attn_core(const bf16_t* __restrict__ Qrow, const bf16_t* __restrict__ Kb, const bf16_t* __restrict__ Vb, const int nk, unsigned char* sm,
                  f32x16 (&O)[2], float& l_out) {
    constexpr int KS = (DQK == 96) ? 208 : 80;
    constexpr int CPR = DQK / 8;
    constexpr int NKC = 64 * CPR;
    const int tid = ltid(), lane = tid & 63, r = lane & 31, h = lane >> 5;
    bf16x8 Qf[DQK / 16];
#pragma unroll
    for (int ks = 0; ks < DQK / 16; ++ks) Qf[ks] = *(const bf16x8*)(Qrow + ks * 16 + h * 8);
#pragma unroll
    for (int i = 0; i < 16; ++i) { O[0][i] = 0.f; O[1][i] = 0.f; }
    float m_run = -1e30f, l_run = 0.f;
    const int nt = nk >> 6;
    u32x4 kreg0 = {0u, 0u, 0u, 0u}, kreg1 = {0u, 0u, 0u, 0u}, vreg;
#define ATT_GLOAD(it_) do { const bf16_t* kp = Kb + (size_t)(it_) * 64 * DQK; \
        if (tid < NKC) kreg0 = *(const u32x4*)(kp + tid * 8); \
        if (DQK == 96 && tid < 256) kreg1 = *(const u32x4*)(kp + (512 + tid) * 8); \
        vreg = *(const u32x4*)(Vb + (size_t)(tid >> 3) * TK + (it_) * 64 + (tid & 7) * 8); } while (0)
#define ATT_LSTORE(buf_) do { unsigned char* kb_ = sm + (buf_) * ATT_BUF; \
        if (tid < NKC) *(u32x4*)(kb_ + (tid / CPR) * KS + (tid % CPR) * 16) = kreg0; \
        if (DQK == 96 && tid < 256) { const int c_ = 512 + tid; *(u32x4*)(kb_ + (c_ / CPR) * KS + (c_ % CPR) * 16) = kreg1; } \
        unsigned char* d_ = kb_ + ATT_VOFF + (tid >> 3) * 136 + (tid & 7) * 16; \
        *(u32x2*)d_ = (u32x2){vreg.x, vreg.y}; *(u32x2*)(d_ + 8) = (u32x2){vreg.z, vreg.w}; } while (0)
    __syncthreads();
    ATT_GLOAD(0); ATT_LSTORE(0);
    __syncthreads();
    for (int it = 0; it < nt; ++it) {
        if (it + 1 < nt) ATT_GLOAD(it + 1);
        const unsigned char* kb = sm + (it & 1) * ATT_BUF; const unsigned char* vb = kb + ATT_VOFF;
        f32x16 S0, S1;
#pragma unroll
        for (int i = 0; i < 16; ++i) { S0[i] = 0.f; S1[i] = 0.f; }
#pragma unroll
        for (int ks = 0; ks < DQK / 16; ++ks) {
            const bf16x8 a0 = *(const bf16x8*)(kb + r * KS + ks * 32 + h * 16);
            const bf16x8 a1 = *(const bf16x8*)(kb + (32 + r) * KS + ks * 32 + h * 16);
            S0 = MFMA32(a0, Qf[ks], S0); S1 = MFMA32(a1, Qf[ks], S1);
        }
        float mx = S0[0];
#pragma unroll
        for (int i = 0; i < 16; ++i) { mx = fmaxf(mx, S0[i]); mx = fmaxf(mx, S1[i]); }
        mx = fmaxf(mx, __shfl_xor(mx, 32));
        const float mn = fmaxf(m_run, mx); const float alpha = __builtin_amdgcn_exp2f(m_run - mn); m_run = mn;
        float ls = 0.f;
#pragma unroll
        for (int i = 0; i < 16; ++i) { S0[i] = __builtin_amdgcn_exp2f(S0[i] - mn); S1[i] = __builtin_amdgcn_exp2f(S1[i] - mn); ls += S0[i] + S1[i]; }
        l_run = l_run * alpha + ls;
#pragma unroll
        for (int i = 0; i < 16; ++i) { O[0][i] *= alpha; O[1][i] *= alpha; }
#pragma unroll
        for (int kt = 0; kt < 2; ++kt)
#pragma unroll
            for (int s = 0; s < 2; ++s) {
                const bf16x8 pb = pack8(kt == 0 ? S0 : S1, s);
#pragma unroll
                for (int dt = 0; dt < 2; ++dt) {
                    const unsigned char* vp = vb + (dt * 32 + r) * 136 + (kt * 32 + 16 * s + 4 * h) * 2;
                    const s16x4 lo = *(const s16x4*)vp, hi = *(const s16x4*)(vp + 16);
                    const bf16x8 va = __builtin_shufflevector(lo, hi, 0, 1, 2, 3, 4, 5, 6, 7);
                    O[dt] = MFMA32(va, pb, O[dt]);
                }
            }
        if (it + 1 < nt) ATT_LSTORE((it + 1) & 1);
        __syncthreads();
    }
    l_out = l_run + __shfl_xor(l_run, 32);
#undef ATT_GLOAD
#undef ATT_LSTORE
}

DI void attn_mla_item(PP p, int q0row, int kbase, int nk, int head, unsigned char* sm) {
    unsigned char* ws = p->ws;
    const int tid = ltid(), lane = tid & 63, wave = tid >> 6, r = lane & 31, h = lane >> 5;
    const int qrow = q0row + 32 * wave + r;
    const bf16_t* Qrow = (const bf16_t*)(ws + OFF_QM) + (size_t)qrow * 384 + head * 96;
    const bf16_t* Kb = (const bf16_t*)(ws + OFF_KM) + ((size_t)head * TK + kbase) * 96;
    const bf16_t* Vb = (const bf16_t*)(ws + OFF_VT) + (size_t)head * 64 * TK + kbase;
    f32x16 O[2]; float lt;
    attn_core<96>(Qrow, Kb, Vb, nk, sm, O, lt);
    const float inv = 1.0f / lt;
    bf16_t* dst = (bf16_t*)(ws + OFF_H) + (size_t)qrow * 1024 + head * 64;
#pragma unroll
    for (int dt = 0; dt < 2; ++dt)
#pragma unroll
        for (int g4 = 0; g4 < 4; ++g4) {
            const f32x4 v = {O[dt][g4 * 4] * inv, O[dt][g4 * 4 + 1] * inv, O[dt][g4 * 4 + 2] * inv, O[dt][g4 * 4 + 3] * inv};
            *(u32x2*)(dst + dt * 32 + 8 * g4 + 4 * h) = pk4(v);
        }
}

DI void attn_diff_item(PP p, int l, int q0row, int kbase, int nk, int head, float lam, float lam_init, unsigned char* sm) {
    unsigned char* ws = p->ws;
    const int tid = ltid(), lane = tid & 63, wave = tid >> 6, r = lane & 31, h = lane >> 5;
    const int qrow = q0row + 32 * wave + r;
    const bf16_t* Vb = (const bf16_t*)(ws + OFF_VDT) + (size_t)head * 64 * TK + kbase;
    f32x16 O1[2], O2[2]; float l1, l2;
    {
        const bf16_t* Qrow = (const bf16_t*)(ws + OFF_QD) + (size_t)qrow * 256 + (head * 2 + 0) * 32;
        const bf16_t* Kb = (const bf16_t*)(ws + OFF_KD) + ((size_t)(head * 2 + 0) * TK + kbase) * 32;
        attn_core<32>(Qrow, Kb, Vb, nk, sm, O1, l1);
    }
    {
        const bf16_t* Qrow = (const bf16_t*)(ws + OFF_QD) + (size_t)qrow * 256 + (head * 2 + 1) * 32;
        const bf16_t* Kb = (const bf16_t*)(ws + OFF_KD) + ((size_t)(head * 2 + 1) * TK + kbase) * 32;
        attn_core<32>(Qrow, Kb, Vb, nk, sm, O2, l2);
    }
    const float i1 = 1.0f / l1, i2 = lam / l2;
    float ss = 0.f;
#pragma unroll
    for (int dt = 0; dt < 2; ++dt)
#pragma unroll
        for (int i = 0; i < 16; ++i) { const float o = O1[dt][i] * i1 - O2[dt][i] * i2; O1[dt][i] = o; ss += o * o; }
    ss += __shfl_xor(ss, 32);
    const float rn = rsqrtf(ss * (1.0f / 64.0f) + EPS) * (1.0f - lam_init);
    const float* gn = p->in[28] + l * 64;
    bf16_t* dst = (bf16_t*)(ws + OFF_H) + (size_t)qrow * 1024 + 768 + head * 64;
#pragma unroll
    for (int dt = 0; dt < 2; ++dt)
#pragma unroll
        for (int g4 = 0; g4 < 4; ++g4) {
            const int d = dt * 32 + 8 * g4 + 4 * h; const f32x4 gv = *(const f32x4*)(gn + d);
            const f32x4 v = {O1[dt][g4 * 4] * rn * gv.x, O1[dt][g4 * 4 + 1] * rn * gv.y, O1[dt][g4 * 4 + 2] * rn * gv.z, O1[dt][g4 * 4 + 3] * rn * gv.w};
            *(u32x2*)(dst + d) = pk4(v);
        }
}

#ifndef PH_MASK
#define PH_MASK 0xffffffffu
#endif
#define PHM(k) ((PH_MASK >> (k)) & 1u)
__global__ void __launch_bounds__(512) fwd_megakernel(Params pk) {
    extern __shared__ __attribute__((aligned(16))) unsigned char lds[];
    cg::grid_group grid = cg::this_grid();
    const int G = gridDim.x, bx = blockIdx.x;
    const int ph_lo = pk.ph_lo, ph_hi = pk.ph_hi;
    for (int ph = ph_lo; ph < ph_hi; ++ph) {
        PP p = (PP)__builtin_amdgcn_kernarg_segment_ptr(); asm volatile("" : "+s"(p));
        unsigned char* ws = p->ws;
        if (ph == 0) {
            if (PHM(0)) p0_phase(p, lds);
        } else if (ph == 17) {
            if (PHM(9)) final_norm_phase(p->out, p->in[32]);
        } else {
            const int l = (ph - 1) >> 3, sub = (ph - 1) & 7;
            const float* mod = (const float*)(ws + OFF_MOD) + (size_t)l * 9 * 6144;
            const float* xa = (l == 0) ? p->in[0] : p->out;
            const float* xb = (l == 0) ? p->in[1] - (size_t)TCTX * 1024 : p->out;
            if (sub == 0) {
                if (PHM(1)) norm_phase(xa, xb, (bf16_t*)(ws + OFF_H), p->in[11] + l * 1024, mod, 0, 1024);
            } else if (sub == 1) {
                EpiU E{(bf16_t*)(ws + OFF_U)};
                if (PHM(2)) gemm_phase((const bf16_t*)(ws + OFF_H), (const bf16_t*)(ws + OFF_WIN) + (size_t)l * 2048 * 1024, 2048, 1024, (bf16_t*)lds, E);
            } else if (sub == 2) {
                for (int idx = bx; idx < 4160; idx += G) {
                    if (idx < 576) { if (PHM(10)) prep_mla(p, l, 0, idx, lds); }
                    else if (idx < 640) { if (PHM(10)) prep_mla(p, l, 1, idx - 576, lds); }
                    else if (idx < 1216) { if (PHM(11)) prep_diff(p, l, 0, idx - 640, lds); }
                    else if (idx < 1280) { if (PHM(11)) prep_diff(p, l, 1, idx - 1216, lds); }
                    else if (idx < 1856) { if (PHM(12)) prep_pool(p, l, idx - 1280, lds); }
                    else if (PHM(13)) { const int q = idx - 1856; lru_item(p, l, q >> 2, q & 3, 1, lds); }
                }
            } else if (sub == 3) {
                const float lam_init = (l == 0) ? 0.2f : 0.35550906759f;
                float lam;
                {
                    const int lane = ltid() & 63; const float* lv = p->in[27] + l * 128; const int e = lane & 31;
                    float p1 = lv[e] * lv[32 + e], p2 = lv[64 + e] * lv[96 + e];
                    p1 += __shfl_xor(p1, 16); p1 += __shfl_xor(p1, 8); p1 += __shfl_xor(p1, 4); p1 += __shfl_xor(p1, 2); p1 += __shfl_xor(p1, 1);
                    p2 += __shfl_xor(p2, 16); p2 += __shfl_xor(p2, 8); p2 += __shfl_xor(p2, 4); p2 += __shfl_xor(p2, 2); p2 += __shfl_xor(p2, 1);
                    lam = expf(p1) - expf(p2) + lam_init;
                }
                for (int idx = bx; idx < 3456; idx += G) {
                    if (idx < 1024) {
                        const int q = idx & 511; const int b = q >> 6, hd = (q >> 4) & 3, qb = q & 15;
                        const int q0row = TCTX + b * 4096 + qb * 256, kbase = 4096 + b * 4608;
                        if (idx < 512) { if (PHM(14)) attn_mla_item(p, q0row, kbase, 4608, hd, lds); }
                        else if (PHM(15)) attn_diff_item(p, l, q0row, kbase, 4608, hd, lam, lam_init, lds);
                    } else if (idx < 1152) {
                        const int q = (idx - 1024) & 63; const int s = q >> 2, hd = q & 3;
                        if (idx < 1088) { if (PHM(14)) attn_mla_item(p, s * 256, s * 256, 256, hd, lds); }
                        else if (PHM(15)) attn_diff_item(p, l, s * 256, s * 256, 256, hd, lam, lam_init, lds);
                    } else if (PHM(13)) { const int q = idx - 1152; lru_item(p, l, q >> 2, q & 3, 2, lds); }
                }
            } else if (sub == 4) {
                EpiRes E{xa, xb, p->out, mod + 2048};
                if (PHM(5)) gemm_phase((const bf16_t*)(ws + OFF_H), (const bf16_t*)(ws + OFF_WOUT) + (size_t)l * 1024 * 1024, 1024, 1024, (bf16_t*)lds, E);
            } else if (sub == 5) {
                if (PHM(1)) norm_phase(p->out, p->out, (bf16_t*)(ws + OFF_H), p->in[12] + l * 1024, mod, 3072, 4096);
            } else if (sub == 6) {
                EpiSwiGLU E{(bf16_t*)(ws + OFF_ACT)};
                if (PHM(7)) gemm_phase((const bf16_t*)(ws + OFF_H), (const bf16_t*)(ws + OFF_WGU) + (size_t)l * 5632 * 1024, 5632, 1024, (bf16_t*)lds, E);
            } else {
                EpiRes E{p->out, p->out, p->out, mod + 5120};
                if (PHM(8)) gemm_phase((const bf16_t*)(ws + OFF_ACT), (const bf16_t*)(ws + OFF_WD) + (size_t)l * 1024 * 2816, 1024, 2816, (bf16_t*)lds, E);
            }
        }
        if (ph + 1 < ph_hi) grid.sync();
    }
}

#ifndef N_LAUNCH_MODE
#define N_LAUNCH_MODE 1
#endif

extern "C" void kernel_launch(void* const* d_in, const int* in_sizes, int n_in, void* d_out, int out_size, void* d_ws, size_t ws_size, hipStream_t stream) {
    static int grid_blocks = 0;
    if (!grid_blocks) {
        int dev = 0, cus = 0, per_cu = 0;
        hipGetDevice(&dev);
        hipDeviceGetAttribute(&cus, hipDeviceAttributeMultiprocessorCount, dev);
        hipFuncSetAttribute((const void*)fwd_megakernel, hipFuncAttributeMaxDynamicSharedMemorySize, LDS_BYTES);
        hipOccupancyMaxActiveBlocksPerMultiprocessor(&per_cu, (const void*)fwd_megakernel, 512, LDS_BYTES);
        if (per_cu < 1) per_cu = 1;
        grid_blocks = cus * per_cu;
        if (ws_size < WS_END) fprintf(stderr, "kernel_launch: workspace too small: %zu < %zu\n", ws_size, (size_t)WS_END);
    }
    Params p{};
    for (int i = 0; i < 33; ++i) p.in[i] = (const float*)d_in[i];
    p.out = (float*)d_out; p.ws = (unsigned char*)d_ws;
    if (N_LAUNCH_MODE == 1) {
        p.ph_lo = 0; p.ph_hi = 18;
        void* args[] = {&p};
        hipError_t e = hipLaunchCooperativeKernel((const void*)fwd_megakernel, dim3(grid_blocks), dim3(512), args, LDS_BYTES, stream);
        if (e != hipSuccess) fprintf(stderr, "cooperative launch failed: %s (grid %d)\n", hipGetErrorString(e), grid_blocks);
    } else {
        for (int ph = 0; ph < 18; ++ph) {
            p.ph_lo = ph; p.ph_hi = ph + 1;
            void* args[] = {&p};
            hipError_t e = hipLaunchCooperativeKernel((const void*)fwd_megakernel, dim3(grid_blocks), dim3(512), args, LDS_BYTES, stream);
            if (e != hipSuccess) { fprintf(stderr, "cooperative launch %d failed: %s (grid %d)\n", ph, hipGetErrorString(e), grid_blocks); break; }
        }
    }
}
```

Before: 4.707 ms.

## Restructure attention core, prefetch LRU carries, template phases, and swap shuffles for bpermute

Attention now processes both differential-attention maps in a single core. K/V loads are double-buffered two tiles ahead. The max rescale is lazy, applied only when a score crosses a threshold, and the max is folded into the score MFMA. The LRU pass-2 carry is computed once per block from aggregates staged in LDS instead of being walked per channel. The phase loop becomes templated per-layer sub-phase functions with uniform SGPR hints, shuffles become ds_bpermute, and the V transpose layouts are permuted to match the new PV reads. The intent is less redundant softmax work, fewer serial global reads and less control overhead. The lazy rescale and the bf16-rounded running max carry some numerical risk.

```diff
diff --git a/kernel.hip b/kernel.hip
--- a/kernel.hip
+++ b/kernel.hip
@@ -55,12 +55,15 @@
 };
 typedef const Params __attribute__((address_space(4)))* PP;
 
+DI int lbid() { int b = blockIdx.x; asm volatile("" : "+s"(b)); return b; }
+DI int lgdim() { int g = gridDim.x; asm volatile("" : "+s"(g)); return g; }
 DI int ltid() { int t = threadIdx.x; asm volatile("" : "+v"(t)); return t; }
 DI unsigned pk_bf16(float lo, float hi) { bf2_t v = {(__bf16)lo, (__bf16)hi}; return __builtin_bit_cast(unsigned, v); }
 DI float bflo(unsigned u) { return __uint_as_float(u << 16); }
 DI float bfhi(unsigned u) { return __uint_as_float(u & 0xffff0000u); }
 DI float bf2f(bf16_t v) { return __uint_as_float(((unsigned)v) << 16); }
 DI u32x2 pk4(f32x4 v) { u32x2 o; o.x = pk_bf16(v.x, v.y); o.y = pk_bf16(v.z, v.w); return o; }
+DI float xshfl(float v, int mask) { const int ln = ltid() & 63; return __int_as_float(__builtin_amdgcn_ds_bpermute((ln ^ mask) << 2, __float_as_int(v))); }
 DI float fast_rcp(float x) { return __builtin_amdgcn_rcpf(x); }
 DI float sigmoidf_(float x) { return fast_rcp(1.0f + __expf(-x)); }
 DI float siluf_(float x) { return x * sigmoidf_(x); }
@@ -119,7 +122,7 @@
     float* cond = (float*)smraw;
     float* red = cond + 9216;
     float* smt = red + 4608;
-    const int G = gridDim.x, bx = blockIdx.x;
+    const int G = lgdim(), bx = lbid();
     if (bx < 192) {
         for (int i = tid; i < 9216; i += 512) { const int r = i >> 10, k = i & 1023; float v = (r == 0) ? p->in[8][k] : p->in[7][(r - 1) * 1024 + k]; cond[i] = siluf_(v); }
         __syncthreads();
@@ -162,12 +165,12 @@
 }
 
 DI float wave_sum(float v) {
-    v += __shfl_xor(v, 32); v += __shfl_xor(v, 16); v += __shfl_xor(v, 8); v += __shfl_xor(v, 4); v += __shfl_xor(v, 2); v += __shfl_xor(v, 1);
+    v += xshfl(v, 32); v += xshfl(v, 16); v += xshfl(v, 8); v += xshfl(v, 4); v += xshfl(v, 2); v += xshfl(v, 1);
     return v;
 }
 DI void norm_phase(const float* xa, const float* xb  , bf16_t* hout, const float* g, const float* mod, int sh_off, int sc_off) {
     const int tid = ltid(), lane = tid & 63, wave = tid >> 6;
-    for (int item = blockIdx.x; item < NTILE; item += gridDim.x) {
+    for (int item = lbid(); item < NTILE; item += lgdim()) {
         const int row0 = item * 64 + wave * 8; const int ci = row0 < TCTX ? 0 : 1 + ((row0 - TCTX) >> 12);
         f32x4 gs[4], sh[4];
 #pragma unroll
@@ -189,7 +192,7 @@
 }
 DI void final_norm_phase(float* x, const float* g) {
     const int tid = ltid(), lane = tid & 63, wave = tid >> 6;
-    for (int item = blockIdx.x; item < NTILE; item += gridDim.x) {
+    for (int item = lbid(); item < NTILE; item += lgdim()) {
         const int row0 = item * 64 + wave * 8;
         f32x4 gs[4];
 #pragma unroll
@@ -284,7 +287,7 @@
 template <class Epi>
 DI void gemm_phase(const bf16_t* A, const bf16_t* Bt, int N, int K, bf16_t* shm, const Epi& E) {
     const int nM = T / 256, nN = N / 256, nwg = nM * nN;
-    for (int i = blockIdx.x; i < nwg; i += gridDim.x) {
+    for (int i = lbid(); i < nwg; i += lgdim()) {
         int wgid = i; { const int q = nwg / 8, r = nwg % 8, xcd = wgid % 8, off = wgid / 8; wgid = (xcd < r ? xcd * (q + 1) : r * (q + 1) + (xcd - r) * q) + off; }
         const int nig = 8 * nN, gid = wgid / nig, fm = gid * 8, gsz = min(nM - fm, 8);
         const int pm = fm + ((wgid % nig) % gsz), pn = (wgid % nig) / gsz;
@@ -350,6 +353,7 @@
 };
 
 DI void prep_mla(PP p, int l, int kind, int idx, unsigned char* sm) {
+    asm volatile("" : "+s"(p));
     unsigned char* ws = p->ws;
     bf16_t* Aq = (bf16_t*)sm;
     bf16_t* Al = (bf16_t*)(sm + 64 * 400);
@@ -372,7 +376,7 @@
             for (int i = 0; i < 3; ++i) { v[i * 8 + 0] = bflo(q[i].x); v[i * 8 + 1] = bfhi(q[i].x); v[i * 8 + 2] = bflo(q[i].y); v[i * 8 + 3] = bfhi(q[i].y); v[i * 8 + 4] = bflo(q[i].z); v[i * 8 + 5] = bfhi(q[i].z); v[i * 8 + 6] = bflo(q[i].w); v[i * 8 + 7] = bfhi(q[i].w); }
 #pragma unroll
             for (int i = 0; i < 24; ++i) ss += v[i] * v[i];
-            ss += __shfl_xor(ss, 1); ss += __shfl_xor(ss, 2); ss += __shfl_xor(ss, 4);
+            ss += xshfl(ss, 1); ss += xshfl(ss, 2); ss += xshfl(ss, 4);
             const float rstd = rsqrtf(ss * (1.0f / 192.0f) + EPS);
             const float* gq = p->in[14] + l * 192 + sub * 24;
 #pragma unroll
@@ -390,7 +394,7 @@
             for (int i = 0; i < 2; ++i) { v[i * 8 + 0] = bflo(q[i].x); v[i * 8 + 1] = bfhi(q[i].x); v[i * 8 + 2] = bflo(q[i].y); v[i * 8 + 3] = bfhi(q[i].y); v[i * 8 + 4] = bflo(q[i].z); v[i * 8 + 5] = bfhi(q[i].z); v[i * 8 + 6] = bflo(q[i].w); v[i * 8 + 7] = bfhi(q[i].w); }
 #pragma unroll
             for (int i = 0; i < 16; ++i) ss += v[i] * v[i];
-            ss += __shfl_xor(ss, 1); ss += __shfl_xor(ss, 2); ss += __shfl_xor(ss, 4);
+            ss += xshfl(ss, 1); ss += xshfl(ss, 2); ss += xshfl(ss, 4);
             const float rstd = rsqrtf(ss * (1.0f / 128.0f) + EPS);
             const float* gk = p->in[16] + l * 128 + sub * 16;
 #pragma unroll
@@ -494,12 +498,13 @@
 #pragma unroll
             for (int m = 0; m < 4; ++m)
 #pragma unroll
-                for (int nt = 0; nt < 4; ++nt) *(u32x2*)(Vt + ((size_t)head * 64 + nt * 16 + fr) * TK + krow0 + m * 16 + fq * 4) = pk4(acc[m][nt]);
+                for (int nt = 0; nt < 4; ++nt) *(u32x2*)(Vt + ((size_t)head * 64 + nt * 16 + fr) * TK + krow0 + m * 16 + (((fq & 1) << 1) | (fq >> 1)) * 4) = pk4(acc[m][nt]);
         }
     }
 }
 
 DI void prep_diff(PP p, int l, int kind, int idx, unsigned char* sm) {
+    asm volatile("" : "+s"(p));
     unsigned char* ws = p->ws;
     bf16_t* Vs = (bf16_t*)sm;
     const bf16_t* U = (const bf16_t*)(ws + OFF_U);
@@ -580,11 +585,15 @@
         for (int j = 0; j < 16; ++j) w[j] = (unsigned)vs[(2 * j) * 264] | ((unsigned)vs[(2 * j + 1) * 264] << 16);
         bf16_t* dst = Vdt + ((size_t)(c >> 6) * 64 + (c & 63)) * TK + krow0 + th * 32;
 #pragma unroll
-        for (int i = 0; i < 4; ++i) *(u32x4*)(dst + i * 8) = (u32x4){w[i * 4], w[i * 4 + 1], w[i * 4 + 2], w[i * 4 + 3]};
+        for (int i = 0; i < 2; ++i) {
+            *(u32x4*)(dst + i * 16) = (u32x4){w[i * 8], w[i * 8 + 1], w[i * 8 + 4], w[i * 8 + 5]};
+            *(u32x4*)(dst + i * 16 + 8) = (u32x4){w[i * 8 + 2], w[i * 8 + 3], w[i * 8 + 6], w[i * 8 + 7]};
+        }
     }
 }
 
 DI void prep_pool(PP p, int l, int tt, unsigned char* sm) {
+    asm volatile("" : "+s"(p));
     unsigned char* ws = p->ws;
     bf16_t* Ps = (bf16_t*)sm;
     bf16_t* Dd = (bf16_t*)(sm + 40960);
@@ -641,6 +650,7 @@
 }
 
 DI void lru_item(PP p, int l, int tt, int g, int pass, unsigned char* sm) {
+    asm volatile("" : "+s"(p));
     unsigned char* ws = p->ws;
     float* Xb = (float*)sm;
     float* Xc = (float*)(sm + 17408);
@@ -653,6 +663,24 @@
     const int tid = ltid(), lane = tid & 63, wave = tid >> 6, fr = lane & 15, fq = lane >> 4;
     const TileInfo ti = tile_info(tt);
     __syncthreads();
+    float hcar = 0.f;
+    if (pass == 2) {
+        float* AG = (float*)(sm + 43008);
+        const int nf = tt - ti.seq_first, nb = ti.seq_nt - 1 - nf;
+        for (int id = tid; id < (ti.seq_nt - 1) * 128; id += 512) {
+            const int slot = id >> 7, ab = (id >> 6) & 1, e = id & 63;
+            int z, tile; if (slot < nf) { z = 0; tile = ti.seq_first + slot; } else { z = 1; tile = ti.seq_first + ti.seq_nt - 1 - (slot - nf); }
+            AG[id] = (ab ? AGGB : AGGA)[((size_t)z * NTILE + tile) * 256 + g * 64 + e];
+        }
+        __syncthreads();
+        if (tid < 128) {
+            const int z = tid >> 6, e = tid & 63;
+            float h = ti.is_lat ? p->in[6][(size_t)((ti.b * 2 + l) * 2 + z) * 256 + g * 64 + e] : 0.f;
+            const int start = z ? nf : 0, cnt = z ? nb : nf;
+            for (int s_ = start; s_ < start + cnt; ++s_) h = AG[s_ * 128 + e] * h + AG[s_ * 128 + 64 + e];
+            hcar = h;
+        }
+    }
     for (int id = tid; id < 536; id += 512) {
         const int j = id >> 3, cc = id & 7; const int pos = ti.n0 - 1 + j;
         f32x4 a = {0.f, 0.f, 0.f, 0.f}, c = {0.f, 0.f, 0.f, 0.f};
@@ -718,13 +746,11 @@
             else { for (int t = 63; t >= 0; --t) { const float a = a_[t * 64]; h = a * h + b_[t * 64]; P *= a; } }
             AGGA[((size_t)z * NTILE + tt) * 256 + ch] = P; AGGB[((size_t)z * NTILE + tt) * 256 + ch] = h;
         } else {
-            float h = ti.is_lat ? p->in[6][(size_t)((ti.b * 2 + l) * 2 + z) * 256 + ch] : 0.f;
+            float h = hcar;
             if (z == 0) {
-                for (int i = ti.seq_first; i < tt; ++i) h = AGGA[((size_t)i) * 256 + ch] * h + AGGB[((size_t)i) * 256 + ch];
                 for (int t = 0; t < 64; ++t) { h = a_[t * 64] * h + b_[t * 64]; b_[t * 64] = h; }
                 if (!ti.is_lat && tt == ti.seq_first + ti.seq_nt - 1) p->out[OUT_ST + (size_t)((ti.b * 2 + l) * 2 + 0) * 256 + ch] = h;
             } else {
-                for (int i = ti.seq_first + ti.seq_nt - 1; i > tt; --i) h = AGGA[((size_t)NTILE + i) * 256 + ch] * h + AGGB[((size_t)NTILE + i) * 256 + ch];
                 for (int t = 63; t >= 0; --t) { h = a_[t * 64] * h + b_[t * 64]; b_[t * 64] = h; }
                 if (!ti.is_lat && tt == ti.seq_first) p->out[OUT_ST + (size_t)((ti.b * 2 + l) * 2 + 1) * 256 + ch] = h;
             }
@@ -751,121 +777,161 @@
     else { pk.x = pk_bf16(x[8], x[9]); pk.y = pk_bf16(x[10], x[11]); pk.z = pk_bf16(x[12], x[13]); pk.w = pk_bf16(x[14], x[15]); }
     return __builtin_bit_cast(bf16x8, pk);
 }
-constexpr int ATT_BUF = 22016, ATT_VOFF = 13312;
-template <int DQK>
-DI void attn_core(const bf16_t* __restrict__ Qrow, const bf16_t* __restrict__ Kb, const bf16_t* __restrict__ Vb, const int nk, unsigned char* sm,
-                  f32x16 (&O)[2], float& l_out) {
+constexpr float ATT_THR = 8.0f;
+template <int DQK, int NMAP>
+DI void attn_core(const bf16_t* __restrict__ Qrow0, const bf16_t* __restrict__ Qrow1, const bf16_t* __restrict__ Kb0, const bf16_t* __restrict__ Kb1,
+                  const bf16_t* __restrict__ Vb, const int nk, unsigned char* sm, f32x16 (&O)[NMAP][2], float (&l_out)[NMAP]) {
     constexpr int KS = (DQK == 96) ? 208 : 80;
     constexpr int CPR = DQK / 8;
-    constexpr int NKC = 64 * CPR;
+    constexpr int KCH = 64 * CPR;
+    constexpr int NKC = NMAP * KCH;
+    constexpr int KBYTES = NMAP * 64 * KS;
+    constexpr int BUF = KBYTES + 64 * 144;
+    constexpr int NKS = DQK / 16;
     const int tid = ltid(), lane = tid & 63, r = lane & 31, h = lane >> 5;
-    bf16x8 Qf[DQK / 16];
-#pragma unroll
-    for (int ks = 0; ks < DQK / 16; ++ks) Qf[ks] = *(const bf16x8*)(Qrow + ks * 16 + h * 8);
-#pragma unroll
-    for (int i = 0; i < 16; ++i) { O[0][i] = 0.f; O[1][i] = 0.f; }
-    float m_run = -1e30f, l_run = 0.f;
+    bf16x8 Qf[NMAP][NKS];
+#pragma unroll
+    for (int ks = 0; ks < NKS; ++ks) { Qf[0][ks] = *(const bf16x8*)(Qrow0 + ks * 16 + h * 8); if (NMAP == 2) Qf[NMAP - 1][ks] = *(const bf16x8*)(Qrow1 + ks * 16 + h * 8); }
+    f32x16 NEGM; float l_run[NMAP], m_run[NMAP]; bf16x8 QM[NMAP];
+    const bf16x8 ONEF = __builtin_bit_cast(bf16x8, (u32x4){h == 0 ? 0x3F80u : 0u, 0u, 0u, 0u});
+#pragma unroll
+    for (int i = 0; i < 16; ++i) NEGM[i] = 0.f;
+#pragma unroll
+    for (int mp = 0; mp < NMAP; ++mp) { l_run[mp] = 0.f; m_run[mp] = 0.f; QM[mp] = __builtin_bit_cast(bf16x8, (u32x4){0u, 0u, 0u, 0u});
+#pragma unroll
+        for (int i = 0; i < 16; ++i) { O[mp][0][i] = 0.f; O[mp][1][i] = 0.f; } }
     const int nt = nk >> 6;
-    u32x4 kreg0 = {0u, 0u, 0u, 0u}, kreg1 = {0u, 0u, 0u, 0u}, vreg;
-#define ATT_GLOAD(it_) do { const bf16_t* kp = Kb + (size_t)(it_) * 64 * DQK; \
-        if (tid < NKC) kreg0 = *(const u32x4*)(kp + tid * 8); \
-        if (DQK == 96 && tid < 256) kreg1 = *(const u32x4*)(kp + (512 + tid) * 8); \
-        vreg = *(const u32x4*)(Vb + (size_t)(tid >> 3) * TK + (it_) * 64 + (tid & 7) * 8); } while (0)
-#define ATT_LSTORE(buf_) do { unsigned char* kb_ = sm + (buf_) * ATT_BUF; \
-        if (tid < NKC) *(u32x4*)(kb_ + (tid / CPR) * KS + (tid % CPR) * 16) = kreg0; \
-        if (DQK == 96 && tid < 256) { const int c_ = 512 + tid; *(u32x4*)(kb_ + (c_ / CPR) * KS + (c_ % CPR) * 16) = kreg1; } \
-        unsigned char* d_ = kb_ + ATT_VOFF + (tid >> 3) * 136 + (tid & 7) * 16; \
-        *(u32x2*)d_ = (u32x2){vreg.x, vreg.y}; *(u32x2*)(d_ + 8) = (u32x2){vreg.z, vreg.w}; } while (0)
-    __syncthreads();
-    ATT_GLOAD(0); ATT_LSTORE(0);
-    __syncthreads();
-    for (int it = 0; it < nt; ++it) {
-        if (it + 1 < nt) ATT_GLOAD(it + 1);
-        const unsigned char* kb = sm + (it & 1) * ATT_BUF; const unsigned char* vb = kb + ATT_VOFF;
-        f32x16 S0, S1;
-#pragma unroll
-        for (int i = 0; i < 16; ++i) { S0[i] = 0.f; S1[i] = 0.f; }
-#pragma unroll
-        for (int ks = 0; ks < DQK / 16; ++ks) {
-            const bf16x8 a0 = *(const bf16x8*)(kb + r * KS + ks * 32 + h * 16);
-            const bf16x8 a1 = *(const bf16x8*)(kb + (32 + r) * KS + ks * 32 + h * 16);
-            S0 = MFMA32(a0, Qf[ks], S0); S1 = MFMA32(a1, Qf[ks], S1);
-        }
-        float mx = S0[0];
-#pragma unroll
-        for (int i = 0; i < 16; ++i) { mx = fmaxf(mx, S0[i]); mx = fmaxf(mx, S1[i]); }
-        mx = fmaxf(mx, __shfl_xor(mx, 32));
-        const float mn = fmaxf(m_run, mx); const float alpha = __builtin_amdgcn_exp2f(m_run - mn); m_run = mn;
-        float ls = 0.f;
-#pragma unroll
-        for (int i = 0; i < 16; ++i) { S0[i] = __builtin_amdgcn_exp2f(S0[i] - mn); S1[i] = __builtin_amdgcn_exp2f(S1[i] - mn); ls += S0[i] + S1[i]; }
-        l_run = l_run * alpha + ls;
-#pragma unroll
-        for (int i = 0; i < 16; ++i) { O[0][i] *= alpha; O[1][i] *= alpha; }
+    u32x4 kreg0[2], kreg1[2], vreg[2];
+    kreg0[0] = kreg0[1] = kreg1[0] = kreg1[1] = (u32x4){0u, 0u, 0u, 0u};
+    const int c0map = tid / KCH, c0w = tid % KCH;
+    const bf16_t* kg0 = (c0map == 0 ? Kb0 : Kb1) + c0w * 8;
+    const int kl0 = c0map * 64 * KS + (c0w / CPR) * KS + (c0w % CPR) * 16;
+    const int c1w = (512 + tid) % KCH;
+    const bf16_t* kg1 = Kb0 + (512 + tid) * 8;
+    const int kl1 = (c1w / CPR) * KS + (c1w % CPR) * 16 + ((512 + tid) / KCH) * 64 * KS;
+    const bf16_t* vg = Vb + (size_t)(tid >> 3) * TK + (tid & 7) * 8;
+    const int vl = KBYTES + (tid >> 3) * 144 + (tid & 7) * 16;
+#define ATT_GLOAD(set_, it_) do { kreg0[set_] = *(const u32x4*)(kg0 + (size_t)(it_) * 64 * DQK); \
+        if (NKC > 512 && tid < NKC - 512) kreg1[set_] = *(const u32x4*)(kg1 + (size_t)(it_) * 64 * DQK); \
+        vreg[set_] = *(const u32x4*)(vg + (it_) * 64); } while (0)
+#define ATT_LSTORE(set_) do { unsigned char* kb_ = sm + (set_) * BUF; \
+        *(u32x4*)(kb_ + kl0) = kreg0[set_]; \
+        if (NKC > 512 && tid < NKC - 512) *(u32x4*)(kb_ + kl1) = kreg1[set_]; \
+        *(u32x4*)(kb_ + vl) = vreg[set_]; } while (0)
+    __syncthreads();
+    ATT_GLOAD(0, 0); ATT_GLOAD(1, 1); ATT_LSTORE(0);
+    __syncthreads();
+    for (int it0 = 0; it0 < nt; it0 += 2) {
+#pragma unroll
+      for (int hf = 0; hf < 2; ++hf) {
+        const int it = it0 + hf;
+        if (it + 2 < nt) ATT_GLOAD(hf, it + 2);
+        const unsigned char* kb = sm + hf * BUF; const unsigned char* vb = kb + KBYTES;
+        bf16x8 P[NMAP][2][2];
+#pragma unroll
+        for (int mp = 0; mp < NMAP; ++mp) {
+            const unsigned char* kbm = kb + mp * 64 * KS;
+            f32x16 S0, S1;
+            if (NMAP == 2) {
+                f32x16 Z;
+#pragma unroll
+                for (int i = 0; i < 16; ++i) Z[i] = 0.f;
+                S0 = MFMA32(ONEF, QM[mp], Z); S1 = S0;
+            }
+#pragma unroll
+            for (int ks = 0; ks < NKS; ++ks) {
+                const bf16x8 a0 = *(const bf16x8*)(kbm + r * KS + ks * 32 + h * 16);
+                const bf16x8 a1 = *(const bf16x8*)(kbm + (32 + r) * KS + ks * 32 + h * 16);
+                if (NMAP == 1 && ks == 0) { S0 = MFMA32(a0, Qf[mp][0], NEGM); S1 = MFMA32(a1, Qf[mp][0], NEGM); }
+                else { S0 = MFMA32(a0, Qf[mp][ks], S0); S1 = MFMA32(a1, Qf[mp][ks], S1); }
+            }
+            float mx = S0[0];
+#pragma unroll
+            for (int i = 0; i < 16; ++i) { mx = fmaxf(mx, S0[i]); mx = fmaxf(mx, S1[i]); }
+            if (it == 0 || __any(mx > ATT_THR)) {
+                const float mxf = fmaxf(mx, xshfl(mx, 32));
+                float d = (it == 0) ? mxf : fmaxf(mxf, 0.f);
+                if (NMAP == 2) { const float mnew = bflo(pk_bf16(m_run[mp] + d, 0.f)); d = mnew - m_run[mp]; m_run[mp] = mnew; QM[mp] = __builtin_bit_cast(bf16x8, (u32x4){h == 0 ? (pk_bf16(-mnew, 0.f) & 0xffffu) : 0u, 0u, 0u, 0u}); }
+                const float sc = (it == 0) ? 1.f : __builtin_amdgcn_exp2f(-d);
+                l_run[mp] *= sc;
+#pragma unroll
+                for (int i = 0; i < 16; ++i) { S0[i] -= d; S1[i] -= d; O[mp][0][i] *= sc; O[mp][1][i] *= sc; if (NMAP == 1) NEGM[i] -= d; }
+            }
+            float ls = 0.f;
+#pragma unroll
+            for (int i = 0; i < 16; ++i) { S0[i] = __builtin_amdgcn_exp2f(S0[i]); S1[i] = __builtin_amdgcn_exp2f(S1[i]); ls += S0[i] + S1[i]; }
+            l_run[mp] += ls;
+            P[mp][0][0] = pack8(S0, 0); P[mp][0][1] = pack8(S0, 1); P[mp][1][0] = pack8(S1, 0); P[mp][1][1] = pack8(S1, 1);
+        }
 #pragma unroll
         for (int kt = 0; kt < 2; ++kt)
 #pragma unroll
             for (int s = 0; s < 2; ++s) {
-                const bf16x8 pb = pack8(kt == 0 ? S0 : S1, s);
 #pragma unroll
                 for (int dt = 0; dt < 2; ++dt) {
-                    const unsigned char* vp = vb + (dt * 32 + r) * 136 + (kt * 32 + 16 * s + 4 * h) * 2;
-                    const s16x4 lo = *(const s16x4*)vp, hi = *(const s16x4*)(vp + 16);
-                    const bf16x8 va = __builtin_shufflevector(lo, hi, 0, 1, 2, 3, 4, 5, 6, 7);
-                    O[dt] = MFMA32(va, pb, O[dt]);
+                    const bf16x8 va = *(const bf16x8*)(vb + (dt * 32 + r) * 144 + (kt * 32 + 16 * s + 8 * h) * 2);
+#pragma unroll
+                    for (int mp = 0; mp < NMAP; ++mp) O[mp][dt] = MFMA32(va, P[mp][kt][s], O[mp][dt]);
                 }
             }
-        if (it + 1 < nt) ATT_LSTORE((it + 1) & 1);
+        if (it + 1 < nt) ATT_LSTORE(1 - hf);
         __syncthreads();
-    }
-    l_out = l_run + __shfl_xor(l_run, 32);
+      }
+    }
+#pragma unroll
+    for (int mp = 0; mp < NMAP; ++mp) l_out[mp] = l_run[mp] + xshfl(l_run[mp], 32);
 #undef ATT_GLOAD
 #undef ATT_LSTORE
 }
 
 DI void attn_mla_item(PP p, int q0row, int kbase, int nk, int head, unsigned char* sm) {
+    asm volatile("" : "+s"(p));
     unsigned char* ws = p->ws;
     const int tid = ltid(), lane = tid & 63, wave = tid >> 6, r = lane & 31, h = lane >> 5;
     const int qrow = q0row + 32 * wave + r;
     const bf16_t* Qrow = (const bf16_t*)(ws + OFF_QM) + (size_t)qrow * 384 + head * 96;
     const bf16_t* Kb = (const bf16_t*)(ws + OFF_KM) + ((size_t)head * TK + kbase) * 96;
     const bf16_t* Vb = (const bf16_t*)(ws + OFF_VT) + (size_t)head * 64 * TK + kbase;
-    f32x16 O[2]; float lt;
-    attn_core<96>(Qrow, Kb, Vb, nk, sm, O, lt);
-    const float inv = 1.0f / lt;
+    f32x16 O[1][2]; float lt[1];
+    attn_core<96, 1>(Qrow, Qrow, Kb, Kb, Vb, nk, sm, O, lt);
+    const float inv = 1.0f / lt[0];
     bf16_t* dst = (bf16_t*)(ws + OFF_H) + (size_t)qrow * 1024 + head * 64;
 #pragma unroll
     for (int dt = 0; dt < 2; ++dt)
 #pragma unroll
         for (int g4 = 0; g4 < 4; ++g4) {
-            const f32x4 v = {O[dt][g4 * 4] * inv, O[dt][g4 * 4 + 1] * inv, O[dt][g4 * 4 + 2] * inv, O[dt][g4 * 4 + 3] * inv};
+            const f32x4 v = {O[0][dt][g4 * 4] * inv, O[0][dt][g4 * 4 + 1] * inv, O[0][dt][g4 * 4 + 2] * inv, O[0][dt][g4 * 4 + 3] * inv};
             *(u32x2*)(dst + dt * 32 + 8 * g4 + 4 * h) = pk4(v);
         }
 }
 
-DI void attn_diff_item(PP p, int l, int q0row, int kbase, int nk, int head, float lam, float lam_init, unsigned char* sm) {
+DI void attn_diff_item(PP p, int l, int q0row, int kbase, int nk, int head, unsigned char* sm) {
+    asm volatile("" : "+s"(p));
     unsigned char* ws = p->ws;
     const int tid = ltid(), lane = tid & 63, wave = tid >> 6, r = lane & 31, h = lane >> 5;
     const int qrow = q0row + 32 * wave + r;
     const bf16_t* Vb = (const bf16_t*)(ws + OFF_VDT) + (size_t)head * 64 * TK + kbase;
-    f32x16 O1[2], O2[2]; float l1, l2;
-    {
-        const bf16_t* Qrow = (const bf16_t*)(ws + OFF_QD) + (size_t)qrow * 256 + (head * 2 + 0) * 32;
-        const bf16_t* Kb = (const bf16_t*)(ws + OFF_KD) + ((size_t)(head * 2 + 0) * TK + kbase) * 32;
-        attn_core<32>(Qrow, Kb, Vb, nk, sm, O1, l1);
-    }
-    {
-        const bf16_t* Qrow = (const bf16_t*)(ws + OFF_QD) + (size_t)qrow * 256 + (head * 2 + 1) * 32;
-        const bf16_t* Kb = (const bf16_t*)(ws + OFF_KD) + ((size_t)(head * 2 + 1) * TK + kbase) * 32;
-        attn_core<32>(Qrow, Kb, Vb, nk, sm, O2, l2);
-    }
-    const float i1 = 1.0f / l1, i2 = lam / l2;
+    const bf16_t* Q0 = (const bf16_t*)(ws + OFF_QD) + (size_t)qrow * 256 + (head * 2) * 32;
+    const bf16_t* K0 = (const bf16_t*)(ws + OFF_KD) + ((size_t)(head * 2) * TK + kbase) * 32;
+    f32x16 O[2][2]; float lt[2];
+    attn_core<32, 2>(Q0, Q0 + 32, K0, K0 + (size_t)TK * 32, Vb, nk, sm, O, lt);
+    int ll = l; asm volatile("" : "+s"(ll));
+    const float lam_init = (ll == 0) ? 0.2f : 0.35550906759f;
+    float lam;
+    {
+        const float* lv = p->in[27] + l * 128; const int e = lane & 31;
+        float p1 = lv[e] * lv[32 + e], p2 = lv[64 + e] * lv[96 + e];
+        p1 += xshfl(p1, 16); p1 += xshfl(p1, 8); p1 += xshfl(p1, 4); p1 += xshfl(p1, 2); p1 += xshfl(p1, 1);
+        p2 += xshfl(p2, 16); p2 += xshfl(p2, 8); p2 += xshfl(p2, 4); p2 += xshfl(p2, 2); p2 += xshfl(p2, 1);
+        lam = expf(p1) - expf(p2) + lam_init;
+    }
+    const float i1 = 1.0f / lt[0], i2 = lam / lt[1];
     float ss = 0.f;
 #pragma unroll
     for (int dt = 0; dt < 2; ++dt)
 #pragma unroll
-        for (int i = 0; i < 16; ++i) { const float o = O1[dt][i] * i1 - O2[dt][i] * i2; O1[dt][i] = o; ss += o * o; }
-    ss += __shfl_xor(ss, 32);
+        for (int i = 0; i < 16; ++i) { const float o = O[0][dt][i] * i1 - O[1][dt][i] * i2; O[0][dt][i] = o; ss += o * o; }
+    ss += xshfl(ss, 32);
     const float rn = rsqrtf(ss * (1.0f / 64.0f) + EPS) * (1.0f - lam_init);
     const float* gn = p->in[28] + l * 64;
     bf16_t* dst = (bf16_t*)(ws + OFF_H) + (size_t)qrow * 1024 + 768 + head * 64;
@@ -874,82 +940,85 @@
 #pragma unroll
         for (int g4 = 0; g4 < 4; ++g4) {
             const int d = dt * 32 + 8 * g4 + 4 * h; const f32x4 gv = *(const f32x4*)(gn + d);
-            const f32x4 v = {O1[dt][g4 * 4] * rn * gv.x, O1[dt][g4 * 4 + 1] * rn * gv.y, O1[dt][g4 * 4 + 2] * rn * gv.z, O1[dt][g4 * 4 + 3] * rn * gv.w};
+            const f32x4 v = {O[0][dt][g4 * 4] * rn * gv.x, O[0][dt][g4 * 4 + 1] * rn * gv.y, O[0][dt][g4 * 4 + 2] * rn * gv.z, O[0][dt][g4 * 4 + 3] * rn * gv.w};
             *(u32x2*)(dst + d) = pk4(v);
         }
 }
 
+#ifndef REP_MASK
+#define REP_MASK 0u
+#endif
 #ifndef PH_MASK
 #define PH_MASK 0xffffffffu
 #endif
 #define PHM(k) ((PH_MASK >> (k)) & 1u)
+template <int L, int SUB>
+DI void run_sub(unsigned char* lds) {
+    PP p = (PP)__builtin_amdgcn_kernarg_segment_ptr(); asm volatile("" : "+s"(p));
+    unsigned char* ws = p->ws;
+    const int G = lgdim(), bx = lbid();
+    constexpr int l = L;
+#define MODP ((const float*)(ws + OFF_MOD) + (size_t)l * 9 * 6144)
+#define XA ((l == 0) ? p->in[0] : (const float*)p->out)
+#define XB ((l == 0) ? p->in[1] - (size_t)TCTX * 1024 : (const float*)p->out)
+    if (SUB == 0) {
+        if (PHM(1)) norm_phase(XA, XB, (bf16_t*)(ws + OFF_H), p->in[11] + l * 1024, MODP, 0, 1024);
+    } else if (SUB == 1) {
+        EpiU E{(bf16_t*)(ws + OFF_U)};
+        if (PHM(2)) gemm_phase((const bf16_t*)(ws + OFF_H), (const bf16_t*)(ws + OFF_WIN) + (size_t)l * 2048 * 1024, 2048, 1024, (bf16_t*)lds, E);
+    } else if (SUB == 2) {
+        for (int idx = bx; idx < 4160; idx += G) {
+            if (idx < 576) { if (PHM(10)) prep_mla(p, l, 0, idx, lds); }
+            else if (idx < 640) { if (PHM(10)) prep_mla(p, l, 1, idx - 576, lds); }
+            else if (idx < 1216) { if (PHM(11)) prep_diff(p, l, 0, idx - 640, lds); }
+            else if (idx < 1280) { if (PHM(11)) prep_diff(p, l, 1, idx - 1216, lds); }
+            else if (idx < 1856) { if (PHM(12)) prep_pool(p, l, idx - 1280, lds); }
+            else if (PHM(13)) { const int q = idx - 1856; lru_item(p, l, q >> 2, q & 3, 1, lds); }
+        }
+    } else if (SUB == 3) {
+        for (int idx = bx; idx < 3456; idx += G) {
+            if (idx < 1024) {
+                const int q = idx & 511; const int b = q >> 6, hd = (q >> 4) & 3, qb = q & 15;
+                const int q0row = TCTX + b * 4096 + qb * 256, kbase = 4096 + b * 4608;
+                if (idx < 512) { if (PHM(14)) attn_mla_item(p, q0row, kbase, 4608, hd, lds); }
+                else if (PHM(15)) attn_diff_item(p, l, q0row, kbase, 4608, hd, lds);
+            } else if (idx < 1152) {
+                const int q = (idx - 1024) & 63; const int s = q >> 2, hd = q & 3;
+                if (idx < 1088) { if (PHM(14)) attn_mla_item(p, s * 256, s * 256, 256, hd, lds); }
+                else if (PHM(15)) attn_diff_item(p, l, s * 256, s * 256, 256, hd, lds);
+            } else if (PHM(13)) { const int q = idx - 1152; lru_item(p, l, q >> 2, q & 3, 2, lds); }
+        }
+    } else if (SUB == 4) {
+        EpiRes E{XA, XB, p->out, MODP + 2048};
+        if (PHM(5)) gemm_phase((const bf16_t*)(ws + OFF_H), (const bf16_t*)(ws + OFF_WOUT) + (size_t)l * 1024 * 1024, 1024, 1024, (bf16_t*)lds, E);
+    } else if (SUB == 5) {
+        if (PHM(1)) norm_phase(p->out, p->out, (bf16_t*)(ws + OFF_H), p->in[12] + l * 1024, MODP, 3072, 4096);
+    } else if (SUB == 6) {
+        EpiSwiGLU E{(bf16_t*)(ws + OFF_ACT)};
+        if (PHM(7)) gemm_phase((const bf16_t*)(ws + OFF_H), (const bf16_t*)(ws + OFF_WGU) + (size_t)l * 5632 * 1024, 5632, 1024, (bf16_t*)lds, E);
+    } else {
+        EpiRes E{p->out, p->out, p->out, MODP + 5120};
+        if (PHM(8)) gemm_phase((const bf16_t*)(ws + OFF_ACT), (const bf16_t*)(ws + OFF_WD) + (size_t)l * 1024 * 2816, 1024, 2816, (bf16_t*)lds, E);
+    }
+#undef MODP
+#undef XA
+#undef XB
+}
+#define RUN_SUB(L_, S_) do { run_sub<L_, S_>(lds); if ((REP_MASK >> (1 + S_)) & 1u) { grid.sync(); run_sub<L_, S_>(lds); } grid.sync(); } while (0)
+
 __global__ void __launch_bounds__(512) fwd_megakernel(Params pk) {
     extern __shared__ __attribute__((aligned(16))) unsigned char lds[];
     cg::grid_group grid = cg::this_grid();
-    const int G = gridDim.x, bx = blockIdx.x;
-    const int ph_lo = pk.ph_lo, ph_hi = pk.ph_hi;
-    for (int ph = ph_lo; ph < ph_hi; ++ph) {
+    {
         PP p = (PP)__builtin_amdgcn_kernarg_segment_ptr(); asm volatile("" : "+s"(p));
-        unsigned char* ws = p->ws;
-        if (ph == 0) {
-            if (PHM(0)) p0_phase(p, lds);
-        } else if (ph == 17) {
-            if (PHM(9)) final_norm_phase(p->out, p->in[32]);
-        } else {
-            const int l = (ph - 1) >> 3, sub = (ph - 1) & 7;
-            const float* mod = (const float*)(ws + OFF_MOD) + (size_t)l * 9 * 6144;
-            const float* xa = (l == 0) ? p->in[0] : p->out;
-            const float* xb = (l == 0) ? p->in[1] - (size_t)TCTX * 1024 : p->out;
-            if (sub == 0) {
-                if (PHM(1)) norm_phase(xa, xb, (bf16_t*)(ws + OFF_H), p->in[11] + l * 1024, mod, 0, 1024);
-            } else if (sub == 1) {
-                EpiU E{(bf16_t*)(ws + OFF_U)};
-                if (PHM(2)) gemm_phase((const bf16_t*)(ws + OFF_H), (const bf16_t*)(ws + OFF_WIN) + (size_t)l * 2048 * 1024, 2048, 1024, (bf16_t*)lds, E);
-            } else if (sub == 2) {
-                for (int idx = bx; idx < 4160; idx += G) {
-                    if (idx < 576) { if (PHM(10)) prep_mla(p, l, 0, idx, lds); }
-                    else if (idx < 640) { if (PHM(10)) prep_mla(p, l, 1, idx - 576, lds); }
-                    else if (idx < 1216) { if (PHM(11)) prep_diff(p, l, 0, idx - 640, lds); }
-                    else if (idx < 1280) { if (PHM(11)) prep_diff(p, l, 1, idx - 1216, lds); }
-                    else if (idx < 1856) { if (PHM(12)) prep_pool(p, l, idx - 1280, lds); }
-                    else if (PHM(13)) { const int q = idx - 1856; lru_item(p, l, q >> 2, q & 3, 1, lds); }
-                }
-            } else if (sub == 3) {
-                const float lam_init = (l == 0) ? 0.2f : 0.35550906759f;
-                float lam;
-                {
-                    const int lane = ltid() & 63; const float* lv = p->in[27] + l * 128; const int e = lane & 31;
-                    float p1 = lv[e] * lv[32 + e], p2 = lv[64 + e] * lv[96 + e];
-                    p1 += __shfl_xor(p1, 16); p1 += __shfl_xor(p1, 8); p1 += __shfl_xor(p1, 4); p1 += __shfl_xor(p1, 2); p1 += __shfl_xor(p1, 1);
-                    p2 += __shfl_xor(p2, 16); p2 += __shfl_xor(p2, 8); p2 += __shfl_xor(p2, 4); p2 += __shfl_xor(p2, 2); p2 += __shfl_xor(p2, 1);
-                    lam = expf(p1) - expf(p2) + lam_init;
-                }
-                for (int idx = bx; idx < 3456; idx += G) {
-                    if (idx < 1024) {
-                        const int q = idx & 511; const int b = q >> 6, hd = (q >> 4) & 3, qb = q & 15;
-                        const int q0row = TCTX + b * 4096 + qb * 256, kbase = 4096 + b * 4608;
-                        if (idx < 512) { if (PHM(14)) attn_mla_item(p, q0row, kbase, 4608, hd, lds); }
-                        else if (PHM(15)) attn_diff_item(p, l, q0row, kbase, 4608, hd, lam, lam_init, lds);
-                    } else if (idx < 1152) {
-                        const int q = (idx - 1024) & 63; const int s = q >> 2, hd = q & 3;
-                        if (idx < 1088) { if (PHM(14)) attn_mla_item(p, s * 256, s * 256, 256, hd, lds); }
-                        else if (PHM(15)) attn_diff_item(p, l, s * 256, s * 256, 256, hd, lam, lam_init, lds);
-                    } else if (PHM(13)) { const int q = idx - 1152; lru_item(p, l, q >> 2, q & 3, 2, lds); }
-                }
-            } else if (sub == 4) {
-                EpiRes E{xa, xb, p->out, mod + 2048};
-                if (PHM(5)) gemm_phase((const bf16_t*)(ws + OFF_H), (const bf16_t*)(ws + OFF_WOUT) + (size_t)l * 1024 * 1024, 1024, 1024, (bf16_t*)lds, E);
-            } else if (sub == 5) {
-                if (PHM(1)) norm_phase(p->out, p->out, (bf16_t*)(ws + OFF_H), p->in[12] + l * 1024, mod, 3072, 4096);
-            } else if (sub == 6) {
-                EpiSwiGLU E{(bf16_t*)(ws + OFF_ACT)};
-                if (PHM(7)) gemm_phase((const bf16_t*)(ws + OFF_H), (const bf16_t*)(ws + OFF_WGU) + (size_t)l * 5632 * 1024, 5632, 1024, (bf16_t*)lds, E);
-            } else {
-                EpiRes E{p->out, p->out, p->out, mod + 5120};
-                if (PHM(8)) gemm_phase((const bf16_t*)(ws + OFF_ACT), (const bf16_t*)(ws + OFF_WD) + (size_t)l * 1024 * 2816, 1024, 2816, (bf16_t*)lds, E);
-            }
-        }
-        if (ph + 1 < ph_hi) grid.sync();
+        if (PHM(0)) p0_phase(p, lds);
+    }
+    grid.sync();
+    RUN_SUB(0, 0); RUN_SUB(0, 1); RUN_SUB(0, 2); RUN_SUB(0, 3); RUN_SUB(0, 4); RUN_SUB(0, 5); RUN_SUB(0, 6); RUN_SUB(0, 7);
+    RUN_SUB(1, 0); RUN_SUB(1, 1); RUN_SUB(1, 2); RUN_SUB(1, 3); RUN_SUB(1, 4); RUN_SUB(1, 5); RUN_SUB(1, 6); RUN_SUB(1, 7);
+    {
+        PP p = (PP)__builtin_amdgcn_kernarg_segment_ptr(); asm volatile("" : "+s"(p));
+        if (PHM(9)) final_norm_phase(p->out, p->in[32]);
     }
 }
 
@@ -972,17 +1041,8 @@
     Params p{};
     for (int i = 0; i < 33; ++i) p.in[i] = (const float*)d_in[i];
     p.out = (float*)d_out; p.ws = (unsigned char*)d_ws;
-    if (N_LAUNCH_MODE == 1) {
-        p.ph_lo = 0; p.ph_hi = 18;
-        void* args[] = {&p};
-        hipError_t e = hipLaunchCooperativeKernel((const void*)fwd_megakernel, dim3(grid_blocks), dim3(512), args, LDS_BYTES, stream);
-        if (e != hipSuccess) fprintf(stderr, "cooperative launch failed: %s (grid %d)\n", hipGetErrorString(e), grid_blocks);
-    } else {
-        for (int ph = 0; ph < 18; ++ph) {
-            p.ph_lo = ph; p.ph_hi = ph + 1;
-            void* args[] = {&p};
-            hipError_t e = hipLaunchCooperativeKernel((const void*)fwd_megakernel, dim3(grid_blocks), dim3(512), args, LDS_BYTES, stream);
-            if (e != hipSuccess) { fprintf(stderr, "cooperative launch %d failed: %s (grid %d)\n", ph, hipGetErrorString(e), grid_blocks); break; }
-        }
-    }
-}
+    p.ph_lo = 0; p.ph_hi = 18;
+    void* args[] = {&p};
+    hipError_t e = hipLaunchCooperativeKernel((const void*)fwd_megakernel, dim3(grid_blocks), dim3(512), args, LDS_BYTES, stream);
+    if (e != hipSuccess) fprintf(stderr, "cooperative launch failed: %s (grid %d)\n", hipGetErrorString(e), grid_blocks);
+}
```

New measurement: 4.327 ms. 1.09x faster.
